# Kernel tuning notes

Measured on AMD Instinct MI355X. Metric: run time of the kernel, lower is better.

## Reference

```python
"""One inference step of a 4-layer hybrid diffusion / flow-matching backbone.
The same weights serve two groups of requests:
  (i)  context pass: x_prompt (BATCH, SEQ, D_MODEL) context tokens, modulated by the
       learned constant c_ctx (D_MODEL,), reading only context tokens (no positions).
  (ii) denoising step: x_sample (DEC_BATCH, DEC_SEQ, D_MODEL) latent tokens on a grid of
       width GRID_W, modulated by c (DEC_BATCH, D_MODEL), reading all latent tokens plus the
       cached per-layer context tensors of PAST_LEN context tokens.
Layer i uses token mixer (i mod 3): 0 = windowed GQA with sink logits, 1 = multi-head latent
attention, 2 = bidirectional gated linear attention; every layer is followed by a squared-ReLU
MLP. adaLN (shift, scale, gate) around both sub-layers, RMSNorm pre-norm, final RMSNorm.

Cache / state inputs (leading dim DEC_BATCH) and returned new_state (leading dim BATCH, with
SEQ in place of PAST_LEN):
  cache_win_k     (DEC_BATCH, N_WIN, PAST_LEN, WIN_KV_HEADS, WIN_HEAD_DIM)
  cache_win_v     (DEC_BATCH, N_WIN, PAST_LEN, WIN_KV_HEADS, WIN_HEAD_DIM)
  cache_mla_ckv   (DEC_BATCH, N_MLA, PAST_LEN, MLA_KV_RANK)
  cache_mla_krope (DEC_BATCH, N_MLA, PAST_LEN, MLA_ROPE)
  state_gla_fwd   (DEC_BATCH, N_GLA, GLA_HEADS, GLA_DK, GLA_DV)
  state_gla_bwd   (DEC_BATCH, N_GLA, GLA_HEADS, GLA_DK, GLA_DV)
Returned tuple:
  (y_prompt (BATCH, SEQ, D_MODEL), y_sample (DEC_BATCH, DEC_SEQ, D_MODEL),
   new_win_k, new_win_v (BATCH, N_WIN, SEQ, WIN_KV_HEADS, WIN_HEAD_DIM),
   new_mla_ckv (BATCH, N_MLA, SEQ, MLA_KV_RANK), new_mla_krope (BATCH, N_MLA, SEQ, MLA_ROPE),
   new_gla_fwd, new_gla_bwd (BATCH, N_GLA, GLA_HEADS, GLA_DK, GLA_DV))
"""
import jax
import jax.numpy as jnp
from jax import lax

D_MODEL = 2048
BATCH = 32
SEQ = 256
DEPTH = 4
DEC_BATCH = 2
DEC_SEQ = 4096
PAST_LEN = 512

GRID_W = 64
N_MIXERS = 3
N_WIN = (DEPTH + 2) // 3
N_MLA = (DEPTH + 1) // 3
N_GLA = DEPTH // 3
Q_BLOCK = 128
EPS = 1e-6
ROPE_BASE = 10000.0
NEG = -1e30
WIN_HEADS = 16
WIN_KV_HEADS = 4
WIN_GROUP = WIN_HEADS // WIN_KV_HEADS
WIN_HEAD_DIM = D_MODEL // WIN_HEADS
WINDOW = 128
MLA_HEADS = 16
MLA_Q_RANK = 512
MLA_KV_RANK = 256
MLA_NOPE = 128
MLA_ROPE = 64
MLA_V = 128
MLA_SCALE = (MLA_NOPE + MLA_ROPE) ** -0.5
GLA_HEADS = 4
GLA_DK = D_MODEL // 2 // GLA_HEADS
GLA_DV = D_MODEL // GLA_HEADS
GLA_GATE_RANK = 16
GLA_TAU = 16.0
GLA_CHUNK = 64
FFN_HIDDEN = 4 * D_MODEL


def rmsnorm(x, g):
    xf = x.astype(jnp.float32)
    y = xf * lax.rsqrt(jnp.mean(xf * xf, axis=-1, keepdims=True) + EPS)
    return (y * g.astype(jnp.float32)).astype(x.dtype)


def modulation(cond, w, b):
    m = jax.nn.silu(cond) @ w + b
    return jnp.split(m[..., None, :], 6, axis=-1)


def modulate(x, g, shift, scale):
    return rmsnorm(x, g) * (1 + scale) + shift


def grid_positions(n_tokens):
    rows = n_tokens // GRID_W
    row = jnp.repeat(jnp.arange(rows, dtype=jnp.int32), GRID_W)
    col = jnp.tile(jnp.arange(GRID_W, dtype=jnp.int32), rows)
    return row, col


def rope_1d(x, pos):
    half = x.shape[-1] // 2
    inv_freq = ROPE_BASE ** (-jnp.arange(half, dtype=jnp.float32) / half)
    ang = pos.astype(jnp.float32)[:, None] * inv_freq[None, :]
    cos = jnp.cos(ang)[None, :, None, :]
    sin = jnp.sin(ang)[None, :, None, :]
    xf = x.astype(jnp.float32)
    x1, x2 = xf[..., :half], xf[..., half:]
    return jnp.concatenate([x1 * cos - x2 * sin, x2 * cos + x1 * sin], axis=-1).astype(x.dtype)


def axial_rope(x):
    row, col = grid_positions(x.shape[1])
    r = x.shape[-1] // 2
    return jnp.concatenate([rope_1d(x[..., :r], row), rope_1d(x[..., r:], col)], axis=-1)


def attn_core(q, k, v, valid, sink):
    s = jnp.einsum('bqhgd,bkhd->bhgqk', q, k, preferred_element_type=jnp.float32)
    if valid is not None:
        s = jnp.where(valid, s, NEG)
    if sink is not None:
        sk = jnp.broadcast_to(sink.astype(jnp.float32)[None, :, :, None, None], s.shape[:-1] + (1,))
        p = jax.nn.softmax(jnp.concatenate([s, sk], axis=-1), axis=-1)[..., :-1]
    else:
        p = jax.nn.softmax(s, axis=-1)
    return jnp.einsum('bhgqk,bkhe->bqhge', p.astype(v.dtype), v)


def dense_attention(q, k, v, sink):
    B, Lq = q.shape[:2]
    nb = Lq // Q_BLOCK
    qb = jnp.moveaxis(q.reshape((B, nb, Q_BLOCK) + q.shape[2:]), 1, 0)
    ob = lax.map(lambda qq: attn_core(qq, k, v, None, sink), qb)
    return jnp.moveaxis(ob, 0, 1).reshape((B, Lq) + ob.shape[3:])


def window_attention(q, k, v, k_ctx, v_ctx, sink):
    B, L = q.shape[:2]
    nb = L // Q_BLOCK
    Lc = k_ctx.shape[1]
    pad = ((0, 0), (Q_BLOCK, Q_BLOCK), (0, 0), (0, 0))
    kp, vp = jnp.pad(k, pad), jnp.pad(v, pad)
    qi = jnp.arange(Q_BLOCK)[:, None]
    kj = jnp.arange(3 * Q_BLOCK)[None, :] - Q_BLOCK
    rel_ok = jnp.abs(kj - qi) <= WINDOW
    ctx_ok = jnp.ones((Q_BLOCK, Lc), dtype=bool)

    def one_block(n):
        start = n * Q_BLOCK
        qq = lax.dynamic_slice_in_dim(q, start, Q_BLOCK, axis=1)
        kk = lax.dynamic_slice_in_dim(kp, start, 3 * Q_BLOCK, axis=1)
        vv = lax.dynamic_slice_in_dim(vp, start, 3 * Q_BLOCK, axis=1)
        key_pos = start + kj
        valid = rel_ok & (key_pos >= 0) & (key_pos < L)
        valid = jnp.concatenate([ctx_ok, valid], axis=1)
        return attn_core(qq, jnp.concatenate([k_ctx, kk], axis=1),
                         jnp.concatenate([v_ctx, vv], axis=1), valid, sink)

    ob = lax.map(one_block, jnp.arange(nb))
    return jnp.moveaxis(ob, 0, 1).reshape((B, L) + ob.shape[3:])


def win_qkv(h, w_qkv):
    B, L, _ = h.shape
    qkv = h @ w_qkv
    nq = WIN_HEADS * WIN_HEAD_DIM
    nkv = WIN_KV_HEADS * WIN_HEAD_DIM
    q = qkv[..., :nq].reshape(B, L, WIN_HEADS, WIN_HEAD_DIM)
    k = qkv[..., nq:nq + nkv].reshape(B, L, WIN_KV_HEADS, WIN_HEAD_DIM)
    v = qkv[..., nq + nkv:].reshape(B, L, WIN_KV_HEADS, WIN_HEAD_DIM)
    return q, k, v


def win_group(q):
    B, L = q.shape[:2]
    return (q * WIN_HEAD_DIM ** -0.5).reshape(B, L, WIN_KV_HEADS, WIN_GROUP, WIN_HEAD_DIM)


def win_context(h, w_qkv, sink, w_o):
    B, L, _ = h.shape
    q, k, v = win_qkv(h, w_qkv)
    o = dense_attention(win_group(q), k, v, sink.reshape(WIN_KV_HEADS, WIN_GROUP))
    return o.reshape(B, L, -1) @ w_o, k, v


def win_latent(h, k_ctx, v_ctx, w_qkv, sink, w_o):
    B, L, _ = h.shape
    q, k, v = win_qkv(h, w_qkv)
    q, k = axial_rope(q), axial_rope(k)
    o = window_attention(win_group(q), k, v, k_ctx, v_ctx, sink.reshape(WIN_KV_HEADS, WIN_GROUP))
    return o.reshape(B, L, -1) @ w_o


def mla_down(h, w_down, q_norm, kv_norm, w_uq):
    B, L, _ = h.shape
    d = h @ w_down
    cq = rmsnorm(d[..., :MLA_Q_RANK], q_norm)
    ckv = rmsnorm(d[..., MLA_Q_RANK:MLA_Q_RANK + MLA_KV_RANK], kv_norm)
    k_rope = d[..., MLA_Q_RANK + MLA_KV_RANK:]
    q = (cq @ w_uq).reshape(B, L, MLA_HEADS, MLA_NOPE + MLA_ROPE)
    return q, ckv, k_rope


def mla_expand(ckv, k_rope, w_ukv):
    B, L, _ = ckv.shape
    kv = (ckv @ w_ukv).reshape(B, L, MLA_HEADS, MLA_NOPE + MLA_V)
    k = jnp.concatenate([kv[..., :MLA_NOPE],
                         jnp.broadcast_to(k_rope[:, :, None, :], (B, L, MLA_HEADS, MLA_ROPE))], axis=-1)
    return k, kv[..., MLA_NOPE:]


def mla_attend(q, k, v, w_o):
    B, L = q.shape[:2]
    o = dense_attention((q * MLA_SCALE)[:, :, :, None, :], k, v, None)
    return o.reshape(B, L, -1) @ w_o


def mla_context(h, w_down, q_norm, w_uq, kv_norm, w_ukv, w_o):
    q, ckv, k_rope = mla_down(h, w_down, q_norm, kv_norm, w_uq)
    k, v = mla_expand(ckv, k_rope, w_ukv)
    return mla_attend(q, k, v, w_o), ckv, k_rope


def mla_latent(h, ckv_ctx, krope_ctx, w_down, q_norm, w_uq, kv_norm, w_ukv, w_o):
    q, ckv, k_rope = mla_down(h, w_down, q_norm, kv_norm, w_uq)
    q = jnp.concatenate([q[..., :MLA_NOPE], axial_rope(q[..., MLA_NOPE:])], axis=-1)
    k_rope = axial_rope(k_rope[:, :, None, :])[:, :, 0, :]
    k_c, v_c = mla_expand(ckv_ctx, krope_ctx, w_ukv)
    k_l, v_l = mla_expand(ckv, k_rope, w_ukv)
    return mla_attend(q, jnp.concatenate([k_c, k_l], axis=1), jnp.concatenate([v_c, v_l], axis=1), w_o)


def gla_log_gate(h, wa1, wa2, ba):
    z = (h @ wa1) @ wa2 + ba
    return jax.nn.log_sigmoid(z.astype(jnp.float32)) / GLA_TAU


def gla_chunk_scan(q, k, v, g, s0):
    B, H, L, _ = q.shape
    n = L // GLA_CHUNK

    def to_chunks(t):
        return jnp.moveaxis(t.reshape(B, H, n, GLA_CHUNK, t.shape[-1]), 2, 0)

    tri = jnp.tril(jnp.ones((GLA_CHUNK, GLA_CHUNK), dtype=bool))

    def step(s, inp):
        qc, kc, vc, gc = inp
        qc, kc, vc = qc.astype(jnp.float32), kc.astype(jnp.float32), vc.astype(jnp.float32)
        b = lax.cumsum(gc.astype(jnp.float32), axis=2)
        b_last = b[:, :, -1:, :]
        q_t = qc * jnp.exp(b)
        k_t = kc * jnp.exp(-b)
        a = jnp.where(tri, jnp.einsum('bhid,bhjd->bhij', q_t, k_t), 0.0)
        o = jnp.einsum('bhij,bhje->bhie', a, vc) + jnp.einsum('bhid,bhde->bhie', q_t, s)
        k_dec = kc * jnp.exp(b_last - b)
        s_new = jnp.exp(b_last)[:, :, 0, :, None] * s + jnp.einsum('bhjd,bhje->bhde', k_dec, vc)
        return s_new, o

    s_fin, o = lax.scan(step, s0.astype(jnp.float32), (to_chunks(q), to_chunks(k), to_chunks(v), to_chunks(g)))
    o = jnp.moveaxis(o, 0, 2).reshape(B, H, L, v.shape[-1])
    return o.astype(v.dtype), s_fin.astype(v.dtype)


def gla_mixer(h, s_f0, s_b0, w_in, wa1, wa2, ba, norm_g, w_o):
    B, L, _ = h.shape
    p = h @ w_in
    nk = GLA_HEADS * GLA_DK
    nv = GLA_HEADS * GLA_DV

    def heads(t, d):
        return t.reshape(B, L, GLA_HEADS, d).transpose(0, 2, 1, 3)

    q = heads(p[..., :nk], GLA_DK) * GLA_DK ** -0.5
    k = heads(p[..., nk:2 * nk], GLA_DK)
    v = heads(p[..., 2 * nk:2 * nk + nv], GLA_DV)
    r = p[..., 2 * nk + nv:]
    g_f = heads(gla_log_gate(h, wa1[0], wa2[0], ba[0]), GLA_DK)
    g_b = heads(gla_log_gate(h, wa1[1], wa2[1], ba[1]), GLA_DK)
    o_f, s_f = gla_chunk_scan(q, k, v, g_f, s_f0)
    flip = lambda t: jnp.flip(t, axis=2)
    o_b, s_b = gla_chunk_scan(flip(q), flip(k), flip(v), flip(g_b), s_b0)
    o = (o_f + flip(o_b)).transpose(0, 2, 1, 3)
    o = rmsnorm(o, norm_g).reshape(B, L, nv) * jax.nn.silu(r)
    return o @ w_o, s_f, s_b


def sqrelu_ffn(h, w1, w2):
    return jnp.square(jax.nn.relu(h @ w1)) @ w2


def setup_inputs(seed: int = 0) -> dict:
    key = jax.random.key(seed)
    ks = jax.random.split(key, 32)

    def nrm(k, shape, s):
        return jax.random.normal(k, shape, jnp.float32) * s

    def gain(k, shape):
        return 1.0 + nrm(k, shape, 0.02)

    D = D_MODEL
    return {
        'x_prompt': nrm(ks[0], (BATCH, SEQ, D), 1.0),
        'x_sample': nrm(ks[1], (DEC_BATCH, DEC_SEQ, D), 1.0),
        'c': nrm(ks[2], (DEC_BATCH, D), 1.0),
        'cache_win_k': nrm(ks[3], (DEC_BATCH, N_WIN, PAST_LEN, WIN_KV_HEADS, WIN_HEAD_DIM), 1.0),
        'cache_win_v': nrm(ks[4], (DEC_BATCH, N_WIN, PAST_LEN, WIN_KV_HEADS, WIN_HEAD_DIM), 1.0),
        'cache_mla_ckv': nrm(ks[5], (DEC_BATCH, N_MLA, PAST_LEN, MLA_KV_RANK), 1.0),
        'cache_mla_krope': nrm(ks[6], (DEC_BATCH, N_MLA, PAST_LEN, MLA_ROPE), 1.0),
        'state_gla_fwd': nrm(ks[7], (DEC_BATCH, N_GLA, GLA_HEADS, GLA_DK, GLA_DV), 1.0),
        'state_gla_bwd': nrm(ks[8], (DEC_BATCH, N_GLA, GLA_HEADS, GLA_DK, GLA_DV), 1.0),
        'c_ctx': nrm(ks[9], (D,), 1.0),
        'ada_w': nrm(ks[10], (DEPTH, D, 6 * D), 0.5 * D ** -0.5),
        'ada_b': nrm(ks[11], (DEPTH, 6 * D), 0.02),
        'norm_g': gain(ks[12], (DEPTH, 2, D)),
        'win_wqkv': nrm(ks[13], (N_WIN, D, (WIN_HEADS + 2 * WIN_KV_HEADS) * WIN_HEAD_DIM), D ** -0.5),
        'win_sink': nrm(ks[14], (N_WIN, WIN_HEADS), 0.5),
        'win_wo': nrm(ks[15], (N_WIN, WIN_HEADS * WIN_HEAD_DIM, D), (WIN_HEADS * WIN_HEAD_DIM) ** -0.5),
        'mla_wdown': nrm(ks[16], (N_MLA, D, MLA_Q_RANK + MLA_KV_RANK + MLA_ROPE), D ** -0.5),
        'mla_q_norm': gain(ks[17], (N_MLA, MLA_Q_RANK)),
        'mla_wuq': nrm(ks[18], (N_MLA, MLA_Q_RANK, MLA_HEADS * (MLA_NOPE + MLA_ROPE)), MLA_Q_RANK ** -0.5),
        'mla_kv_norm': gain(ks[19], (N_MLA, MLA_KV_RANK)),
        'mla_wukv': nrm(ks[20], (N_MLA, MLA_KV_RANK, MLA_HEADS * (MLA_NOPE + MLA_V)), MLA_KV_RANK ** -0.5),
        'mla_wo': nrm(ks[21], (N_MLA, MLA_HEADS * MLA_V, D), (MLA_HEADS * MLA_V) ** -0.5),
        'gla_win': nrm(ks[22], (N_GLA, D, 2 * GLA_HEADS * GLA_DK + 2 * GLA_HEADS * GLA_DV), D ** -0.5),
        'gla_wa1': nrm(ks[23], (N_GLA, 2, D, GLA_GATE_RANK), D ** -0.5),
        'gla_wa2': nrm(ks[24], (N_GLA, 2, GLA_GATE_RANK, GLA_HEADS * GLA_DK), GLA_GATE_RANK ** -0.5),
        'gla_ba': nrm(ks[25], (N_GLA, 2, GLA_HEADS * GLA_DK), 0.1),
        'gla_norm': gain(ks[26], (N_GLA, GLA_DV)),
        'gla_wo': nrm(ks[27], (N_GLA, GLA_HEADS * GLA_DV, D), (GLA_HEADS * GLA_DV) ** -0.5),
        'ffn_w1': nrm(ks[28], (DEPTH, D, FFN_HIDDEN), D ** -0.5),
        'ffn_w2': nrm(ks[29], (DEPTH, FFN_HIDDEN, D), FFN_HIDDEN ** -0.5),
        'final_norm': gain(ks[30], (D,)),
    }


def reference(x_prompt, x_sample, c, cache_win_k, cache_win_v, cache_mla_ckv, cache_mla_krope,
              state_gla_fwd, state_gla_bwd, c_ctx, ada_w, ada_b, norm_g, win_wqkv, win_sink, win_wo,
              mla_wdown, mla_q_norm, mla_wuq, mla_kv_norm, mla_wukv, mla_wo, gla_win, gla_wa1,
              gla_wa2, gla_ba, gla_norm, gla_wo, ffn_w1, ffn_w2, final_norm):
    xp, xs = x_prompt, x_sample
    wk, wv, mc, mr, gf, gb = [], [], [], [], [], []
    for i in range(DEPTH):
        kind, j = i % N_MIXERS, i // N_MIXERS
        p_sh1, p_sc1, p_g1, p_sh2, p_sc2, p_g2 = modulation(c_ctx, ada_w[i], ada_b[i])
        s_sh1, s_sc1, s_g1, s_sh2, s_sc2, s_g2 = modulation(c, ada_w[i], ada_b[i])
        hp = modulate(xp, norm_g[i, 0], p_sh1, p_sc1)
        hs = modulate(xs, norm_g[i, 0], s_sh1, s_sc1)
        if kind == 0:
            yp, kc, vc = win_context(hp, win_wqkv[j], win_sink[j], win_wo[j])
            ys = win_latent(hs, cache_win_k[:, j], cache_win_v[:, j], win_wqkv[j], win_sink[j], win_wo[j])
            wk.append(kc)
            wv.append(vc)
        elif kind == 1:
            yp, ckv, kr = mla_context(hp, mla_wdown[j], mla_q_norm[j], mla_wuq[j], mla_kv_norm[j],
                                      mla_wukv[j], mla_wo[j])
            ys = mla_latent(hs, cache_mla_ckv[:, j], cache_mla_krope[:, j], mla_wdown[j], mla_q_norm[j],
                            mla_wuq[j], mla_kv_norm[j], mla_wukv[j], mla_wo[j])
            mc.append(ckv)
            mr.append(kr)
        else:
            zeros = jnp.zeros((xp.shape[0], GLA_HEADS, GLA_DK, GLA_DV), jnp.float32)
            yp, sf, sb = gla_mixer(hp, zeros, zeros, gla_win[j], gla_wa1[j], gla_wa2[j], gla_ba[j],
                                   gla_norm[j], gla_wo[j])
            ys, _, _ = gla_mixer(hs, state_gla_fwd[:, j], state_gla_bwd[:, j], gla_win[j], gla_wa1[j],
                                 gla_wa2[j], gla_ba[j], gla_norm[j], gla_wo[j])
            gf.append(sf)
            gb.append(sb)
        xp = xp + p_g1 * yp
        xs = xs + s_g1 * ys
        xp = xp + p_g2 * sqrelu_ffn(modulate(xp, norm_g[i, 1], p_sh2, p_sc2), ffn_w1[i], ffn_w2[i])
        xs = xs + s_g2 * sqrelu_ffn(modulate(xs, norm_g[i, 1], s_sh2, s_sc2), ffn_w1[i], ffn_w2[i])
    y_prompt = rmsnorm(xp, final_norm)
    y_sample = rmsnorm(xs, final_norm)
    new_win_k = jnp.stack(wk, axis=1)
    new_win_v = jnp.stack(wv, axis=1)
    new_mla_ckv = jnp.stack(mc, axis=1)
    new_mla_krope = jnp.stack(mr, axis=1)
    new_gla_fwd = jnp.stack(gf, axis=1)
    new_gla_bwd = jnp.stack(gb, axis=1)
    return (y_prompt, y_sample, new_win_k, new_win_v, new_mla_ckv, new_mla_krope, new_gla_fwd, new_gla_bwd)
```

## Files before the change

kernel.hip:

```cpp
#include <hip/hip_runtime.h>
#include <cstdio>
#include <cstdint>
namespace pg8 {
#define PG8_LAS __attribute__((address_space(3)))
typedef unsigned short bf16_t;
typedef short bf16x8 __attribute__((ext_vector_type(8)));
typedef float f32x4 __attribute__((ext_vector_type(4)));
typedef unsigned u32x4 __attribute__((ext_vector_type(4)));
constexpr int BM = 256, BK = 64, HALF = 128, HTB = HALF * BK * 2  , STAGE_BYTES = 8 * HTB, NXCD = 8, WGM = 8;

__host__ __device__ __forceinline__ int lds_byte(int r, int c) { const int st = (r >> 4) * 2 + (c >> 5), rr = r & 15, cc = c & 31, ob = rr * 64 + cc * 2; return st * 1024 + (ob ^ (((ob >> 9) & 1) << 5)); }
__host__ __device__ __forceinline__ void stage_rc(int b, int& R, int& C) { const int st = b / 1024, sb = b % 1024, swz = sb ^ (((sb >> 9) & 1) << 5); R = (st >> 1) * 16 + swz / 64; C = (st & 1) * 32 + (swz % 64) / 2; }
__host__ __device__ __forceinline__ int perm32(int rho) { const int n = rho >> 4, i = rho & 15; return 8 * (i >> 2) + 4 * n + (i & 3); }

struct Unit { int pm, pn; };
struct Gemm { const bf16_t* A; const bf16_t* Bt; int M, N, K; };

struct StaticOrder {
    int nM, nN, nwg, G, c;
    __host__ __device__ void init(int M, int N, int G_, int c_) { nM = M / BM; nN = N / BM; nwg = nM * nN; G = G_; c = c_; }
    __host__ __device__ bool next(int i, Unit& u) const {
        const long L = (long)i * G + c; if (L >= nwg) return false;
        int wgid = (int)L; { const int q = nwg / NXCD, r = nwg % NXCD, xcd = wgid % NXCD, off = wgid / NXCD; wgid = (xcd < r ? xcd * (q + 1) : r * (q + 1) + (xcd - r) * q) + off; }
        const int nig = WGM * nN, gid = wgid / nig, fm = gid * WGM, gsz = (nM - fm) < WGM ? (nM - fm) : WGM;
        u.pm = fm + ((wgid % nig) % gsz); u.pn = (wgid % nig) / gsz; return true;
    }
    __device__ __forceinline__ void a_ready(const Unit&) const {}
    __device__ __forceinline__ void done(const Unit&) const {}
};
__device__ __forceinline__ unsigned cvt_pk_bf16(float lo, float hi) { unsigned r; asm volatile("v_cvt_pk_bf16_f32 %0, %1, %2" : "=v"(r) : "v"(lo), "v"(hi)); return r; }
typedef float f32x2 __attribute__((ext_vector_type(2)));
template <class Epi, class Sched, bool ALIGN_EPI = false, bool SP2 = false>
__device__ __forceinline__ void gemm_phase(PG8_LAS unsigned char* lds, const Gemm g, const Sched& S, const Epi& E) {
    const int tid = threadIdx.x, wid = __builtin_amdgcn_readfirstlane(tid >> 6), lane = tid & 63, wr = wid >> 2, wc = wid & 3, fr = lane & 15, fq = lane >> 4;
    const int K = g.K, nt = K / BK;
    unsigned voffA[2], voffB[2];
#pragma unroll
    for (int i = 0; i < 2; ++i) { int R, C; stage_rc(tid * 16 + i * 8192, R, C); const int Rb = Epi::PERM ? ((R & ~31) + perm32(R & 31)) : R;
        voffA[i] = (unsigned)(R * K + C) * 2u; voffB[i] = (unsigned)(Rb * K + C) * 2u; }
    const size_t kstep = (size_t)(BK * 2);
    const size_t hstep = (size_t)HALF * K * 2;
    const size_t tstep = 2 * hstep;
    const unsigned ldsw = (unsigned)wid * 1024u;
    const int aoff = lds_byte(wr * 64 + fr, fq * 8), boff = lds_byte(wc * 32 + fr, fq * 8);
#define PG8_SA(b, h) (((b) * 2 + (h)) * HTB)
#define PG8_SB(b, h) ((4 + (b) * 2 + (h)) * HTB)
#define PG8_STAGE(bufoff, gbase, voff) do { _Pragma("unroll") for (int _i = 0; _i < 2; ++_i) \
        __builtin_amdgcn_global_load_lds((const unsigned*)((const char*)(gbase) + (voff)[_i]), (PG8_LAS unsigned*)(lds + (bufoff) + ldsw + _i * 8192), 16, 0, 0); } while (0)
#define PG8_LDA(dst, b, h) do { _Pragma("unroll") for (int m = 0; m < 4; ++m) _Pragma("unroll") for (int k = 0; k < 2; ++k) dst[m][k] = *(const PG8_LAS bf16x8*)(lds + PG8_SA(b, h) + aoff + m * 2048 + k * 1024); } while (0)
#define PG8_LDB(dst, b, h) do { _Pragma("unroll") for (int n = 0; n < 2; ++n) _Pragma("unroll") for (int k = 0; k < 2; ++k) dst[n][k] = *(const PG8_LAS bf16x8*)(lds + PG8_SB(b, h) + boff + n * 2048 + k * 1024); } while (0)
#define PG8_MMA(ai, bj, At, Bt) do { __builtin_amdgcn_s_setprio(1); _Pragma("unroll") for (int m = 0; m < 4; ++m) _Pragma("unroll") for (int n = 0; n < 2; ++n) _Pragma("unroll") for (int k = 0; k < 2; ++k) \
        acc[ai][bj][m][n] = __builtin_amdgcn_mfma_f32_16x16x32_bf16(Bt[n][k], At[m][k], acc[ai][bj][m][n], 0, 0, 0); __builtin_amdgcn_s_setprio(0); } while (0)
#define PG8_WAIT_V(n) asm volatile("s_waitcnt vmcnt(" #n ")" ::: "memory")
#define PG8_WAIT_L(n) asm volatile("s_waitcnt lgkmcnt(" #n ")" ::: "memory")
#define PG8_BAR __builtin_amdgcn_s_barrier()
#define PG8_SCHED __builtin_amdgcn_sched_barrier(0)
    Unit cur, nxt; int ui = 0;
    if (!S.next(0, cur)) return;
    f32x4 acc[2][2][4][2];
#pragma unroll
    for (int a = 0; a < 2; ++a)
#pragma unroll
        for (int b = 0; b < 2; ++b)
#pragma unroll
            for (int m = 0; m < 4; ++m)
#pragma unroll
                for (int n = 0; n < 2; ++n) acc[a][b][m][n] = (f32x4){0.f, 0.f, 0.f, 0.f};
    bf16x8 At[4][2], B0[2][2], B1[2][2];
    const char* cA = (const char*)g.A + (size_t)cur.pm * tstep; const char* cB = (const char*)g.Bt + (size_t)cur.pn * tstep;
    S.a_ready(cur);
    if constexpr (SP2) {
        PG8_STAGE(PG8_SB(0, 0), cB, voffB); PG8_STAGE(PG8_SB(0, 1), cB + hstep, voffB); PG8_STAGE(PG8_SA(0, 0), cA, voffA); PG8_STAGE(PG8_SA(0, 1), cA + hstep, voffA);
        if (wr == 1) PG8_BAR;
        PG8_WAIT_V(2); PG8_BAR;
        PG8_STAGE(PG8_SB(1, 0), cB + kstep, voffB); PG8_STAGE(PG8_SA(1, 0), cA + kstep, voffA); PG8_STAGE(PG8_SB(1, 1), cB + hstep + kstep, voffB);
        PG8_WAIT_V(6); PG8_BAR;
    } else {
        PG8_STAGE(PG8_SB(0, 0), cB, voffB); PG8_STAGE(PG8_SA(0, 0), cA, voffA); PG8_STAGE(PG8_SB(0, 1), cB + hstep, voffB); PG8_STAGE(PG8_SA(0, 1), cA + hstep, voffA);
        if (wr == 1) PG8_BAR;
        PG8_WAIT_V(4); PG8_BAR;
        PG8_STAGE(PG8_SB(1, 0), cB + kstep, voffB); PG8_STAGE(PG8_SA(1, 0), cA + kstep, voffA); PG8_STAGE(PG8_SB(1, 1), cB + hstep + kstep, voffB);
        PG8_WAIT_V(6); PG8_BAR;
    }
    for (;;) {
        const bool has_next = S.next(ui + 1, nxt);
        const char* nA = has_next ? (const char*)g.A + (size_t)nxt.pm * tstep : cA; const char* nB = has_next ? (const char*)g.Bt + (size_t)nxt.pn * tstep : cB;
        for (int t = 0; t < nt; t += 2) {
            const bool last = (t == nt - 2);
            const char* a1 = cA + (size_t)(t + 1) * kstep;
            const char* a2 = last ? nA : cA + (size_t)(t + 2) * kstep; const char* b2 = last ? nB : cB + (size_t)(t + 2) * kstep;
            const char* a3 = a2 + kstep; const char* b3 = b2 + kstep;
            if (last && has_next) S.a_ready(nxt);
            if constexpr (SP2) {
            PG8_LDB(B0, 0, 0); PG8_LDB(B1, 0, 1); PG8_SCHED; PG8_LDA(At, 0, 0); PG8_STAGE(PG8_SA(1, 1), a1 + hstep, voffA);
            PG8_WAIT_V(8); PG8_WAIT_L(0); PG8_BAR; PG8_MMA(0, 0, At, B0); PG8_MMA(0, 1, At, B1); PG8_BAR; PG8_SCHED;
            PG8_LDA(At, 0, 1); PG8_STAGE(PG8_SB(0, 0), b2, voffB); PG8_STAGE(PG8_SB(0, 1), b2 + hstep, voffB); PG8_STAGE(PG8_SA(0, 0), a2, voffA);
            PG8_WAIT_V(8); PG8_WAIT_L(0); PG8_BAR; PG8_MMA(1, 0, At, B0); PG8_MMA(1, 1, At, B1); PG8_BAR; PG8_SCHED;
            PG8_LDB(B0, 1, 0); PG8_LDB(B1, 1, 1); PG8_SCHED; PG8_LDA(At, 1, 0); PG8_STAGE(PG8_SA(0, 1), a2 + hstep, voffA);
            PG8_WAIT_V(8); PG8_WAIT_L(0); PG8_BAR; PG8_MMA(0, 0, At, B0); PG8_MMA(0, 1, At, B1); PG8_BAR; PG8_SCHED;
            PG8_LDA(At, 1, 1); PG8_STAGE(PG8_SB(1, 0), b3, voffB); PG8_STAGE(PG8_SB(1, 1), b3 + hstep, voffB); PG8_STAGE(PG8_SA(1, 0), a3, voffA);
            PG8_WAIT_V(8); PG8_WAIT_L(0); PG8_BAR; PG8_MMA(1, 0, At, B0); PG8_MMA(1, 1, At, B1); PG8_BAR; PG8_SCHED;
            } else {
            PG8_LDB(B0, 0, 0); PG8_SCHED; PG8_LDA(At, 0, 0); PG8_STAGE(PG8_SA(1, 1), a1 + hstep, voffA);
            PG8_WAIT_L(8); PG8_BAR; PG8_WAIT_L(0); PG8_MMA(0, 0, At, B0); PG8_BAR; PG8_SCHED;
            PG8_LDB(B1, 0, 1); PG8_STAGE(PG8_SB(0, 0), b2, voffB);
            PG8_BAR; PG8_WAIT_L(0); PG8_MMA(0, 1, At, B1); PG8_BAR;
            PG8_LDA(At, 0, 1); PG8_STAGE(PG8_SA(0, 0), a2, voffA);
            PG8_BAR; PG8_WAIT_L(0); PG8_MMA(1, 0, At, B0); PG8_BAR; PG8_SCHED;
            PG8_STAGE(PG8_SB(0, 1), b2 + hstep, voffB);
            PG8_WAIT_V(6); PG8_BAR; PG8_MMA(1, 1, At, B1); PG8_BAR;
            PG8_LDB(B0, 1, 0); PG8_SCHED; PG8_LDA(At, 1, 0); PG8_STAGE(PG8_SA(0, 1), a2 + hstep, voffA);
            PG8_WAIT_L(8); PG8_BAR; PG8_WAIT_L(0); PG8_MMA(0, 0, At, B0); PG8_BAR; PG8_SCHED;
            PG8_LDB(B1, 1, 1); PG8_STAGE(PG8_SB(1, 0), b3, voffB);
            PG8_BAR; PG8_WAIT_L(0); PG8_MMA(0, 1, At, B1); PG8_BAR;
            PG8_LDA(At, 1, 1); PG8_STAGE(PG8_SA(1, 0), a3, voffA);
            PG8_BAR; PG8_WAIT_L(0); PG8_MMA(1, 0, At, B0); PG8_BAR; PG8_SCHED;
            PG8_STAGE(PG8_SB(1, 1), b3 + hstep, voffB);
            PG8_WAIT_V(6); PG8_BAR; PG8_MMA(1, 1, At, B1); PG8_BAR;
            }
        }
        if constexpr (ALIGN_EPI) { if (wr == 0) PG8_BAR; }
        if constexpr (!Epi::AFTER_DRAIN) { E(acc, cur, wr, wc, fr, fq); S.done(cur); }
        if (!has_next) break;
#pragma unroll
        for (int a = 0; a < 2; ++a)
#pragma unroll
            for (int b = 0; b < 2; ++b)
#pragma unroll
                for (int m = 0; m < 4; ++m)
#pragma unroll
                    for (int n = 0; n < 2; ++n) acc[a][b][m][n] = (f32x4){0.f, 0.f, 0.f, 0.f};
        cur = nxt; cA = nA; cB = nB; ++ui;
        if constexpr (ALIGN_EPI) { if (wr == 1) PG8_BAR; }
    }
    PG8_WAIT_V(0);
    if constexpr (!ALIGN_EPI) { if (wr == 0) PG8_BAR; }
    PG8_BAR;
    if constexpr (Epi::AFTER_DRAIN) { E.fused(acc, cur, wr, wc, fr, fq, lds, wid, lane); S.done(cur); }
#undef PG8_SA
#undef PG8_SB
#undef PG8_STAGE
#undef PG8_LDA
#undef PG8_LDB
#undef PG8_MMA
#undef PG8_WAIT_V
#undef PG8_WAIT_L
#undef PG8_BAR
#undef PG8_SCHED
}
}

#define GAS __attribute__((address_space(1)))
#define LAS __attribute__((address_space(3)))
typedef unsigned short bf16;
typedef unsigned v4u __attribute__((ext_vector_type(4)));
typedef unsigned v2u __attribute__((ext_vector_type(2)));
typedef float f32x4 __attribute__((ext_vector_type(4)));
typedef float f32x2 __attribute__((ext_vector_type(2)));
typedef float f32x16 __attribute__((ext_vector_type(16)));
typedef short bf16x8 __attribute__((ext_vector_type(8)));
typedef short s16x4 __attribute__((ext_vector_type(4)));
typedef GAS unsigned gu32;
#define RLX_AGENT __ATOMIC_RELAXED, __HIP_MEMORY_SCOPE_AGENT
#define LDS_WAIT() asm volatile("s_waitcnt lgkmcnt(0)" ::: "memory")
#define VM_WAIT() asm volatile("s_waitcnt vmcnt(0)" ::: "memory")
#define SBAR() __builtin_amdgcn_sched_barrier(0)
__device__ __forceinline__ unsigned f2bf(float f) { unsigned u = __builtin_bit_cast(unsigned, f); return (u + 0x7fffu + ((u >> 16) & 1u)) >> 16; }
__device__ __forceinline__ unsigned pk2(float lo, float hi) { return f2bf(lo) | (f2bf(hi) << 16); }
__device__ __forceinline__ float bf2f(unsigned short b) { return __builtin_bit_cast(float, (unsigned)b << 16); }
__device__ __forceinline__ unsigned cvtpk(float lo, float hi) { unsigned r; asm volatile("v_cvt_pk_bf16_f32 %0, %1, %2" : "=v"(r) : "v"(lo), "v"(hi)); return r; }
__device__ __forceinline__ float wave_sum(float v) {
#pragma unroll
    for (int o = 1; o < 64; o <<= 1) v += __shfl_xor(v, o);
    return v;
}
#define XB_TMO      128
#define XB_XCNT(j)  (256  + 64 * (j))
#define XB_XSUB(j)  (1280 + 64 * (j))
#define XB_XGEN(j)  (2304 + 64 * (j))
#define XB_TOP      3328
#define XB_TOPGEN   3392
#define XCD_BAR_WORDS 3456
#define XB_SPIN_CAP (1u << 18)

__device__ __forceinline__ unsigned xb_ld(unsigned* p)              { return __hip_atomic_load(p, __ATOMIC_RELAXED, __HIP_MEMORY_SCOPE_AGENT); }
__device__ __forceinline__ unsigned xb_add(unsigned* p, unsigned v) { return __hip_atomic_fetch_add(p, v, __ATOMIC_RELAXED, __HIP_MEMORY_SCOPE_AGENT); }
__device__ __forceinline__ unsigned xb_xcc_id() { return (unsigned)__builtin_amdgcn_s_getreg((3 << 11) | 20) & 0xFu; }
#define XB_SPIN(cond, bar) do { unsigned _sp = 0; while (cond) { __builtin_amdgcn_s_sleep(1); \
    if ((++_sp & 255u) == 0u) { if (xb_ld(&(bar)[XB_TMO])) break; if (_sp > XB_SPIN_CAP) { atomicAdd(&(bar)[XB_TMO], 1u); break; } } } } while (0)

struct XcdBarrier {
    unsigned* bar; unsigned x;
    volatile LAS unsigned* st;
};

__device__ __forceinline__ XcdBarrier xcd_barrier_post(unsigned* bar, volatile LAS unsigned* st) {
    XcdBarrier b; b.bar = bar; b.x = xb_xcc_id(); b.st = st;
    if (threadIdx.x == 0) (void)xb_add(&bar[XB_XCNT(b.x)], 1u);
    return b;
}
__device__ __forceinline__ void xcd_barrier_complete(unsigned* bar, unsigned x, unsigned& nloc, unsigned& nx) {
    const unsigned G = gridDim.x * gridDim.y * gridDim.z;
    unsigned sum, cnt, mine, sp = 0u;
    for (;;) {
        sum = 0u; cnt = 0u; mine = 0u;
#pragma unroll
        for (unsigned j = 0; j < 16; ++j) { const unsigned c = xb_ld(&bar[XB_XCNT(j)]); sum += c; cnt += (c > 0u) ? 1u : 0u; mine = (j == x) ? c : mine; }
        if (sum == G) break;
        __builtin_amdgcn_s_sleep(1);
        if ((++sp & 255u) == 0u) { if (xb_ld(&bar[XB_TMO])) break; if (sp > XB_SPIN_CAP) { atomicAdd(&bar[XB_TMO], 1u); break; } }
    }
    nloc = mine > 0u ? mine : 1u; nx = cnt > 0u ? cnt : 1u;
}

__device__ __forceinline__ void xcd_barrier(const XcdBarrier& b) {
    asm volatile("s_waitcnt vmcnt(0)" ::: "memory");
    __syncthreads();
    if (threadIdx.x == 0) {
        unsigned* bar = b.bar;
        __builtin_amdgcn_s_waitcnt(0);
        unsigned nloc = b.st[0], nx = b.st[1];
        if (nloc == 0u) { xcd_barrier_complete(bar, b.x, nloc, nx); b.st[0] = nloc; b.st[1] = nx; }
        const unsigned old = xb_add(&bar[XB_XSUB(b.x)], 1u);
        const unsigned gen = old / nloc;
        if (old + 1u == (gen + 1u) * nloc) {
            __builtin_amdgcn_fence(__ATOMIC_RELEASE, "agent");
            asm volatile("s_waitcnt vmcnt(0)" ::: "memory");
            const unsigned og = xb_add(&bar[XB_TOP], 1u);
            const unsigned tg = og / nx;
            if (og + 1u == (tg + 1u) * nx) xb_add(&bar[XB_TOPGEN], 1u);
            else XB_SPIN(xb_ld(&bar[XB_TOPGEN]) == tg, bar);
            __builtin_amdgcn_fence(__ATOMIC_ACQUIRE, "agent");
            xb_add(&bar[XB_XGEN(b.x)], 1u);
            asm volatile("s_waitcnt vmcnt(0)" ::: "memory");
        } else {
            XB_SPIN(xb_ld(&bar[XB_XGEN(b.x)]) == gen, bar);
            __builtin_amdgcn_fence(__ATOMIC_ACQUIRE, "agent");
            asm volatile("s_waitcnt vmcnt(0)" ::: "memory");
        }
    }
    __syncthreads();
}

constexpr int NWAVES = 8;
constexpr int DM = 2048, MTOK = 16384, MP = 8192, FFH = 8192;
constexpr float EPS = 1e-6f;
constexpr size_t MiB = 1u << 20;
constexpr size_t WS_CTL = 0, CTL_ZERO_BYTES = 1 * MiB;
constexpr size_t WS_MOD = 1 * MiB;
constexpr size_t WS_TABW = 2 * MiB;
constexpr size_t WS_TABM = 2 * MiB + 65536;
constexpr size_t WS_W1T = 4 * MiB;
constexpr size_t WS_W2T = 132 * MiB;
constexpr size_t WS_WQKVT = 260 * MiB;
constexpr size_t WS_WWOT = 284 * MiB;
constexpr size_t WS_MWDT = 300 * MiB;
constexpr size_t WS_MWUQT = 304 * MiB;
constexpr size_t WS_MWUKVT = 307 * MiB;
constexpr size_t WS_MWOT = 309 * MiB;
constexpr size_t WS_GWINT = 317 * MiB;
constexpr size_t WS_GWOT = 342 * MiB;
constexpr size_t WS_CTXK = 350 * MiB;
constexpr size_t WS_CTXV = 352 * MiB;
constexpr size_t WS_X = 354 * MiB;
constexpr size_t WS_H = 482 * MiB;
constexpr size_t WS_AO = 546 * MiB;
constexpr size_t WS_SCR = 610 * MiB;
constexpr size_t WS_HID = WS_SCR;
constexpr size_t WS_WQ = WS_SCR, WS_WK = WS_SCR + 64 * MiB, WS_WV = WS_SCR + 80 * MiB;
constexpr size_t WS_MD = WS_SCR, WS_MCQ = WS_SCR + 64 * MiB, WS_MCKV = WS_SCR + 80 * MiB, WS_MKR = WS_SCR + 89 * MiB, WS_MQ = WS_SCR + 92 * MiB, WS_MKN = WS_SCR + 188 * MiB, WS_MV = WS_SCR + 256 * MiB;
constexpr size_t WS_GQ = WS_SCR, WS_GK = WS_SCR + 32 * MiB, WS_GV = WS_SCR + 64 * MiB, WS_GR = WS_SCR + 128 * MiB, WS_GU = WS_SCR + 192 * MiB,
                 WS_GQT = WS_SCR + 194 * MiB, WS_GKD = WS_SCR + 258 * MiB, WS_GAM = WS_SCR + 322 * MiB, WS_GDEC = WS_SCR + 338 * MiB, WS_GOF = WS_SCR + 340 * MiB, WS_GOB = WS_SCR + 468 * MiB;
constexpr size_t WS_END = WS_SCR + 596 * MiB;
constexpr size_t O_YP = 0, O_YS = 16777216, O_WK = 33554432, O_WV = 41943040, O_CKV = 50331648, O_KR = 52428800, O_GF = 52953088, O_GB = 69730304, O_END = 86507520;
constexpr int CW_BAR = 4096;
constexpr int RING_BYTES = 131072, MISC_OFF = 135168 + 320, LDS_BYTES = 147456;

struct Args {
    const float* in[32]; float* out; unsigned char* ws; int ph_lo, ph_hi, li, pad; unsigned long long rep_mask; int rep_n, pad2;
};
enum { I_XP = 0, I_XS, I_C, I_CWK, I_CWV, I_CCKV, I_CKR, I_SGF, I_SGB, I_CCTX, I_ADAW, I_ADAB, I_NORMG, I_WQKV, I_SINK, I_WWO, I_MWD, I_MQN, I_MWUQ, I_MKVN, I_MWUKV, I_MWO,
       I_GWIN, I_GWA1, I_GWA2, I_GBA, I_GNORM, I_GWO, I_W1, I_W2, I_FNORM };

__device__ __forceinline__ int cond_of_pm(int pm) { return pm < 32 ? 0 : (pm >> 4) - 1; }

struct EpiResid {
    static constexpr bool PERM = true, AFTER_DRAIN = false;
    const float* xp; const float* xs; float* X; const float* gate; int first;
    __device__ __forceinline__ void operator()(const pg8::f32x4 (&acc)[2][2][4][2], const pg8::Unit& u, int wr, int wc, int fr, int fq) const {
        const int row0 = u.pm * 256 + wr * 64 + fr, col0 = u.pn * 256 + wc * 32 + 8 * fq;
        const float* gp = gate + (size_t)cond_of_pm(u.pm) * 12288 + col0;
        f32x4 gv[2][2];
#pragma unroll
        for (int bj = 0; bj < 2; ++bj)
#pragma unroll
            for (int n = 0; n < 2; ++n) gv[bj][n] = *(const f32x4*)(gp + bj * 128 + 4 * n);
#pragma unroll
        for (int ai = 0; ai < 2; ++ai)
#pragma unroll
            for (int m = 0; m < 4; ++m) {
                const int row = row0 + ai * 128 + m * 16;
                const float* sp = first ? (row < MP ? xp + (size_t)row * DM : xs + (size_t)(row - MP) * DM) : X + (size_t)row * DM;
                float* dp = X + (size_t)row * DM;
#pragma unroll
                for (int bj = 0; bj < 2; ++bj)
#pragma unroll
                    for (int n = 0; n < 2; ++n) {
                        const int c = col0 + bj * 128 + 4 * n;
                        const f32x4 xv = *(const f32x4*)(sp + c);
                        *(f32x4*)(dp + c) = xv + gv[bj][n] * acc[ai][bj][m][n];
                    }
            }
    }
};

struct EpiRelu2 {
    static constexpr bool PERM = true, AFTER_DRAIN = false;
    bf16* O; int ldc;
    __device__ __forceinline__ void operator()(const pg8::f32x4 (&acc)[2][2][4][2], const pg8::Unit& u, int wr, int wc, int fr, int fq) const {
        const int row0 = u.pm * 256 + wr * 64 + fr, col0 = u.pn * 256 + wc * 32 + 8 * fq;
#pragma unroll
        for (int ai = 0; ai < 2; ++ai)
#pragma unroll
            for (int m = 0; m < 4; ++m) {
                bf16* rp = O + (size_t)(row0 + ai * 128 + m * 16) * ldc + col0;
#pragma unroll
                for (int bj = 0; bj < 2; ++bj) {
                    f32x4 a = acc[ai][bj][m][0], b = acc[ai][bj][m][1];
                    a = __builtin_elementwise_max(a, (f32x4){0.f, 0.f, 0.f, 0.f}); b = __builtin_elementwise_max(b, (f32x4){0.f, 0.f, 0.f, 0.f});
                    a = a * a; b = b * b;
                    v4u w; w.x = cvtpk(a[0], a[1]); w.y = cvtpk(a[2], a[3]); w.z = cvtpk(b[0], b[1]); w.w = cvtpk(b[2], b[3]);
                    *(v4u*)(rp + bj * 128) = w;
                }
            }
    }
};

struct EpiF32 {
    static constexpr bool PERM = true, AFTER_DRAIN = false;
    float* O; int ldc;
    __device__ __forceinline__ void operator()(const pg8::f32x4 (&acc)[2][2][4][2], const pg8::Unit& u, int wr, int wc, int fr, int fq) const {
        const int row0 = u.pm * 256 + wr * 64 + fr, col0 = u.pn * 256 + wc * 32 + 8 * fq;
#pragma unroll
        for (int ai = 0; ai < 2; ++ai)
#pragma unroll
            for (int m = 0; m < 4; ++m) {
                float* rp = O + (size_t)(row0 + ai * 128 + m * 16) * ldc + col0;
#pragma unroll
                for (int bj = 0; bj < 2; ++bj) { *(f32x4*)(rp + bj * 128) = acc[ai][bj][m][0]; *(f32x4*)(rp + bj * 128 + 4) = acc[ai][bj][m][1]; }
            }
    }
};

__device__ __forceinline__ v4u pack8(const f32x4& a, const f32x4& b) { v4u w; w.x = cvtpk(a[0], a[1]); w.y = cvtpk(a[2], a[3]); w.z = cvtpk(b[0], b[1]); w.w = cvtpk(b[2], b[3]); return w; }

struct EpiQkvWin {
    static constexpr bool PERM = true, AFTER_DRAIN = false;
    bf16 *Q, *K, *V; float* outk; float* outv; int j; const f32x2* tab;
    __device__ __forceinline__ void operator()(const pg8::f32x4 (&acc)[2][2][4][2], const pg8::Unit& u, int wr, int wc, int fr, int fq) const {
        const int row0 = u.pm * 256 + wr * 64 + fr, cl = wc * 32 + 8 * fq;
        const int pn = u.pn; const bool sample = u.pm >= 32;
        const int ug = 4 * wc + fq, idx0 = (ug & 7) * 4, d1 = (ug < 8 ? 0 : 64) + idx0;
#pragma unroll
        for (int ai = 0; ai < 2; ++ai)
#pragma unroll
            for (int m = 0; m < 4; ++m) {
                const int row = row0 + ai * 128 + m * 16;
                f32x4 cs0 = {1.f, 0.f, 1.f, 0.f}, cs1 = {1.f, 0.f, 1.f, 0.f};
                if (sample && pn < 10) { const int t = row & 4095, pos = (ug < 8) ? (t >> 6) : (t & 63); const f32x4* tp = (const f32x4*)(tab + pos * 32 + idx0); cs0 = tp[0]; cs1 = tp[1]; }
#pragma unroll
                for (int bj = 0; bj < 2; ++bj) {
                    f32x4 a = acc[ai][bj][m][0], b = acc[ai][bj][m][1];
                    if (pn < 10) {
                        if (sample) {
                            const f32x4 co = {cs0[0], cs0[2], cs1[0], cs1[2]}, si = {cs0[1], cs0[3], cs1[1], cs1[3]};
                            const f32x4 na = a * co - b * si, nb = b * co + a * si; a = na; b = nb;
                        }
                        if (pn < 8) { *(v4u*)(Q + (size_t)row * 2048 + pn * 256 + bj * 128 + cl) = pack8(a, b); }
                        else {
                            const int kvh = (pn - 8) * 2 + bj;
                            *(v4u*)(K + (size_t)row * 512 + kvh * 128 + cl) = pack8(a, b);
                            if (!sample) { float* op = outk + ((size_t)(u.pm * 2 + j) * 256 + (row & 255)) * 512 + kvh * 128 + d1; *(f32x4*)op = a; *(f32x4*)(op + 32) = b; }
                        }
                    } else {
                        const int kvh = (pn - 10) * 2 + bj;
                        *(v4u*)(V + (size_t)row * 512 + kvh * 128 + cl) = pack8(a, b);
                        if (!sample) { float* op = outv + ((size_t)(u.pm * 2 + j) * 256 + (row & 255)) * 512 + kvh * 128 + cl; *(f32x4*)op = a; *(f32x4*)(op + 4) = b; }
                    }
                }
            }
    }
};

struct EpiMlaQ {
    static constexpr bool PERM = true, AFTER_DRAIN = false;
    bf16* Q; const f32x2* tab;
    __device__ __forceinline__ void operator()(const pg8::f32x4 (&acc)[2][2][4][2], const pg8::Unit& u, int wr, int wc, int fr, int fq) const {
        const int row0 = u.pm * 256 + wr * 64 + fr, col0 = u.pn * 256 + wc * 32 + 8 * fq;
        const bool sample = u.pm >= 32;
#pragma unroll
        for (int bj = 0; bj < 2; ++bj) {
            const int c0 = col0 + bj * 128, p0 = c0 % 192; const bool isr = p0 >= 128; const int ug = isr ? ((p0 - 128) >> 3) : 0, idx0 = (ug & 3) * 4;
#pragma unroll
            for (int ai = 0; ai < 2; ++ai)
#pragma unroll
                for (int m = 0; m < 4; ++m) {
                    const int row = row0 + ai * 128 + m * 16;
                    f32x4 a = acc[ai][bj][m][0], b = acc[ai][bj][m][1];
                    if (sample) {
                        const int t = row & 4095, pos = (ug < 4) ? (t >> 6) : (t & 63); const f32x4* tp = (const f32x4*)(tab + pos * 16 + idx0); const f32x4 cs0 = tp[0], cs1 = tp[1];
                        const f32x4 co = {cs0[0], cs0[2], cs1[0], cs1[2]}, si = {cs0[1], cs0[3], cs1[1], cs1[3]};
                        const f32x4 na = a * co - b * si, nb = b * co + a * si;
                        if (isr) { a = na; b = nb; }
                    }
                    *(v4u*)(Q + (size_t)row * 3072 + c0) = pack8(a, b);
                }
        }
    }
};

struct EpiMlaKV {
    static constexpr bool PERM = true, AFTER_DRAIN = false;
    bf16 *KN, *V;
    __device__ __forceinline__ void operator()(const pg8::f32x4 (&acc)[2][2][4][2], const pg8::Unit& u, int wr, int wc, int fr, int fq) const {
        const int row0 = u.pm * 256 + wr * 64 + fr, cl = u.pn * 128 + wc * 32 + 8 * fq;
#pragma unroll
        for (int ai = 0; ai < 2; ++ai)
#pragma unroll
            for (int m = 0; m < 4; ++m) {
                const size_t ro = (size_t)(row0 + ai * 128 + m * 16) * 2048 + cl;
                *(v4u*)(KN + ro) = pack8(acc[ai][0][m][0], acc[ai][0][m][1]);
                *(v4u*)(V + ro) = pack8(acc[ai][1][m][0], acc[ai][1][m][1]);
            }
    }
};

struct EpiGlaIn {
    static constexpr bool PERM = true, AFTER_DRAIN = false;
    bf16 *q, *k, *v, *r; float* uo;
    __device__ __forceinline__ void operator()(const pg8::f32x4 (&acc)[2][2][4][2], const pg8::Unit& u, int wr, int wc, int fr, int fq) const {
        const int row0 = u.pm * 256 + wr * 64 + fr, cl = wc * 32 + 8 * fq; const int pn = u.pn;
#pragma unroll
        for (int ai = 0; ai < 2; ++ai)
#pragma unroll
            for (int m = 0; m < 4; ++m) {
                const int row = row0 + ai * 128 + m * 16;
#pragma unroll
                for (int bj = 0; bj < 2; ++bj) {
                    f32x4 a = acc[ai][bj][m][0], b = acc[ai][bj][m][1];
                    const int c = pn * 256 + bj * 128 + cl;
                    if (pn < 4) { a = a * 0.0625f; b = b * 0.0625f; *(v4u*)(q + (size_t)row * 1024 + c) = pack8(a, b); }
                    else if (pn < 8) { *(v4u*)(k + (size_t)row * 1024 + (c - 1024)) = pack8(a, b); }
                    else if (pn < 16) { *(v4u*)(v + (size_t)row * 2048 + (c - 2048)) = pack8(a, b); }
                    else if (pn < 24) { *(v4u*)(r + (size_t)row * 2048 + (c - 4096)) = pack8(a, b); }
                    else if (bj == 0 && wc == 0) { float* op = uo + (size_t)row * 32 + 8 * fq; *(f32x4*)op = a; *(f32x4*)(op + 4) = b; }
                }
            }
    }
};

struct Frame {
    LAS unsigned char* lds; unsigned char* ldsg;
    int tid, lane, wave, G, bx;
    const float* const* in; float* out; unsigned char* ws;
};
#define WSP(T, off) ((T*)(F.ws + (off)))

__device__ __forceinline__ int perm_win(int p) { const int u = p >> 3, v = p & 7; return (u < 8 ? 0 : 64) + (u & 7) * 4 + (v & 3) + ((v & 4) ? 32 : 0); }
__device__ __forceinline__ int perm_mla(int p) { const int u = p >> 3, v = p & 7; return (u < 4 ? 0 : 32) + (u & 3) * 4 + (v & 3) + ((v & 4) ? 16 : 0); }
__device__ __forceinline__ int srcmap(int mode, int n) {
    if (mode == 1) { if (n >= 2560) return n; return (n & ~127) + perm_win(n & 127); }
    if (mode == 2) { if (n < 768) return n; if (n >= 832) return -1; return 768 + perm_mla(n - 768); }
    if (mode == 3) { const int hh = n / 192, p = n - hh * 192; if (p < 128) return n; return hh * 192 + 128 + perm_mla(p - 128); }
    return n;
}
__device__ __forceinline__ void tr_item(const float* W, int K, int Nsrc, int nblk, bf16* WT, int mode, LAS float* scr, int item, int lane) {
    const int kb = item / nblk, nb = item - kb * nblk, k0 = 64 * kb, n0 = 64 * nb;
    const int ln = (lane & 15) * 4, lk = lane >> 4;
    const int sc = srcmap(mode, n0 + ln);
    f32x4 v[16];
    const float* Wp = W + (size_t)(k0 + lk) * Nsrc + (sc >= 0 ? sc : 0);
#pragma unroll
    for (int i = 0; i < 16; ++i) v[i] = sc >= 0 ? *(const f32x4*)(Wp + (size_t)(4 * i) * Nsrc) : (f32x4){0.f, 0.f, 0.f, 0.f};
#pragma unroll
    for (int i = 0; i < 16; ++i) { LAS float* d = scr + (4 * i + lk) * 65 + ln; d[0] = v[i][0]; d[1] = v[i][1]; d[2] = v[i][2]; d[3] = v[i][3]; }
    LDS_WAIT(); asm volatile("" ::: "memory");
    const int c = lane & 7;
#pragma unroll
    for (int jj = 0; jj < 8; ++jj) { const int n = (lane >> 3) + 8 * jj; const LAS float* s = scr + (8 * c) * 65 + n;
        v4u o; o.x = pk2(s[0 * 65], s[1 * 65]); o.y = pk2(s[2 * 65], s[3 * 65]); o.z = pk2(s[4 * 65], s[5 * 65]); o.w = pk2(s[6 * 65], s[7 * 65]);
        *(GAS v4u*)(WT + (size_t)(n0 + n) * K + k0 + 8 * c) = o; }
    LDS_WAIT(); asm volatile("" ::: "memory");
}

__device__ __forceinline__ void p0_prologue(Frame& F) {
    const int tid = F.tid, lane = F.lane, wave = F.wave;
    for (int it = F.bx; it < 192; it += F.G) {
        const int l = it / 48, nb = it - l * 48;
        LAS float* sl = (LAS float*)F.lds; LAS float* red = sl + 3 * 2048;
        for (int e = tid; e < 3 * 2048; e += 512) { const int c = e >> 11, k = e & 2047; const float v = (c == 0) ? F.in[I_CCTX][k] : F.in[I_C][(c - 1) * 2048 + k]; sl[e] = v / (1.f + __expf(-v)); }
        __syncthreads();
        const float* Wp = F.in[I_ADAW] + ((size_t)l * 2048 + wave * 256) * 12288 + nb * 256 + lane * 4;
        f32x4 a0 = {0.f, 0.f, 0.f, 0.f}, a1 = a0, a2 = a0;
        for (int k = 0; k < 256; k += 8) {
            f32x4 w[8];
#pragma unroll
            for (int jj = 0; jj < 8; ++jj) w[jj] = *(const f32x4*)(Wp + (size_t)(k + jj) * 12288);
#pragma unroll
            for (int jj = 0; jj < 8; ++jj) { const int kk = wave * 256 + k + jj; a0 += w[jj] * sl[kk]; a1 += w[jj] * sl[2048 + kk]; a2 += w[jj] * sl[4096 + kk]; }
        }
        *(LAS f32x4*)(red + (wave * 3 + 0) * 256 + lane * 4) = a0; *(LAS f32x4*)(red + (wave * 3 + 1) * 256 + lane * 4) = a1; *(LAS f32x4*)(red + (wave * 3 + 2) * 256 + lane * 4) = a2;
        __syncthreads();
        for (int e = tid; e < 768; e += 512) { const int c = e >> 8, n = e & 255; float s = F.in[I_ADAB][l * 12288 + nb * 256 + n];
#pragma unroll
            for (int w8 = 0; w8 < 8; ++w8) s += red[(w8 * 3 + c) * 256 + n];
            WSP(float, WS_MOD)[(size_t)(l * 3 + c) * 12288 + nb * 256 + n] = s; }
        __syncthreads();
    }
    if (F.bx == F.G - 1) {
        for (int e = tid; e < 64 * 32; e += 512) { const int pos = e >> 5, i = e & 31; const float inv = exp2f(-(float)i * (13.287712379549449f / 32.f)); const float ang = (float)pos * inv;
            WSP(f32x2, WS_TABW)[e] = (f32x2){cosf(ang), sinf(ang)}; }
        for (int e = tid; e < 64 * 16; e += 512) { const int pos = e >> 4, i = e & 15; const float inv = exp2f(-(float)i * (13.287712379549449f / 16.f)); const float ang = (float)pos * inv;
            WSP(f32x2, WS_TABM)[e] = (f32x2){cosf(ang), sinf(ang)}; }
    }
    const int gt = F.bx * 512 + tid, NGT = F.G * 512;
    for (int e = gt; e < 2 * 2 * 512 * 512; e += NGT) {
        const int c = e & 511, pos = (e >> 9) & 511, b = (e >> 18) & 1, jj = e >> 19;
        const size_t sbase = (((size_t)b * 2 + jj) * 512 + pos) * 512;
        WSP(bf16, WS_CTXK)[e] = (bf16)f2bf(F.in[I_CWK][sbase + (c & ~127) + perm_win(c & 127)]);
        WSP(bf16, WS_CTXV)[e] = (bf16)f2bf(F.in[I_CWV][sbase + c]);
    }
    for (int e = gt; e < 256 * 2048; e += NGT) { const int n = e >> 11, k = e & 2047; float v = 0.f; if (n < 32) v = F.in[I_GWA1][((size_t)(n >> 4) * 2048 + k) * 16 + (n & 15)];
        WSP(bf16, WS_GWINT)[(size_t)(6144 + n) * 2048 + k] = (bf16)f2bf(v); }
    LAS float* scr = (LAS float*)(F.lds + wave * 16640);
    constexpr int C_W1 = 32 * 128, C_W2 = 128 * 32, C_QKV = 32 * 48, C_WO = 32 * 32, C_MWD = 32 * 16, C_MUQ = 8 * 48, C_MUKV = 4 * 64, C_GWIN = 32 * 96;
    constexpr int NITEMS = 4 * C_W1 + 4 * C_W2 + 2 * C_QKV + 2 * C_WO + C_MWD + C_MUQ + C_MUKV + C_WO + C_GWIN + C_WO;
    const bool bal = (F.G == 256); constexpr int NA = 19, NITA = 256 * NWAVES * NA;
    const int gw = F.bx * NWAVES + wave, NGW = F.G * NWAVES;
    const int nmine = bal ? (NA + (F.bx >= 192 ? (NITEMS - NITA - ((F.bx - 192) * NWAVES + wave) + 511) / 512 : 0)) : (NITEMS - gw + NGW - 1) / NGW;
    for (int q = 0; q < nmine; ++q) {
        const int it = bal ? (q < NA ? gw + q * NGW : NITA + ((F.bx - 192) * NWAVES + wave) + (q - NA) * 512) : gw + q * NGW;
        int r = it;
        if (r < 4 * C_W1) { const int l = r / C_W1; r -= l * C_W1; tr_item(F.in[I_W1] + (size_t)l * 2048 * 8192, 2048, 8192, 128, WSP(bf16, WS_W1T) + (size_t)l * 8192 * 2048, 0, scr, r, lane); continue; } r -= 4 * C_W1;
        if (r < 4 * C_W2) { const int l = r / C_W2; r -= l * C_W2; tr_item(F.in[I_W2] + (size_t)l * 8192 * 2048, 8192, 2048, 32, WSP(bf16, WS_W2T) + (size_t)l * 2048 * 8192, 0, scr, r, lane); continue; } r -= 4 * C_W2;
        if (r < 2 * C_QKV) { const int l = r / C_QKV; r -= l * C_QKV; tr_item(F.in[I_WQKV] + (size_t)l * 2048 * 3072, 2048, 3072, 48, WSP(bf16, WS_WQKVT) + (size_t)l * 3072 * 2048, 1, scr, r, lane); continue; } r -= 2 * C_QKV;
        if (r < 2 * C_WO) { const int l = r / C_WO; r -= l * C_WO; tr_item(F.in[I_WWO] + (size_t)l * 2048 * 2048, 2048, 2048, 32, WSP(bf16, WS_WWOT) + (size_t)l * 2048 * 2048, 0, scr, r, lane); continue; } r -= 2 * C_WO;
        if (r < C_MWD) { tr_item(F.in[I_MWD], 2048, 832, 16, WSP(bf16, WS_MWDT), 2, scr, r, lane); continue; } r -= C_MWD;
        if (r < C_MUQ) { tr_item(F.in[I_MWUQ], 512, 3072, 48, WSP(bf16, WS_MWUQT), 3, scr, r, lane); continue; } r -= C_MUQ;
        if (r < C_MUKV) { tr_item(F.in[I_MWUKV], 256, 4096, 64, WSP(bf16, WS_MWUKVT), 0, scr, r, lane); continue; } r -= C_MUKV;
        if (r < C_WO) { tr_item(F.in[I_MWO], 2048, 2048, 32, WSP(bf16, WS_MWOT), 0, scr, r, lane); continue; } r -= C_WO;
        if (r < C_GWIN) { tr_item(F.in[I_GWIN], 2048, 6144, 96, WSP(bf16, WS_GWINT), 0, scr, r, lane); continue; } r -= C_GWIN;
        tr_item(F.in[I_GWO], 2048, 2048, 32, WSP(bf16, WS_GWOT), 0, scr, r, lane);
    }
}

__device__ __forceinline__ const float* x_row(Frame& F, int L, int row) {
    return L == 0 ? (row < MP ? F.in[I_XP] + (size_t)row * DM : F.in[I_XS] + (size_t)(row - MP) * DM) : WSP(float, WS_X) + (size_t)row * DM;
}
__device__ __forceinline__ void mod_phase(Frame& F, int L, int which, int first) {
    const int gw = F.bx * NWAVES + F.wave, NGW = F.G * NWAVES, lane = F.lane;
    for (int rb = gw; rb < MTOK / 8; rb += NGW) {
        const int row0 = rb * 8, cond = row0 < MP ? 0 : (row0 >> 12) - 1;
        const float* mv = WSP(float, WS_MOD) + (size_t)(L * 3 + cond) * 12288 + (which ? 3 * 2048 : 0);
        const float* g = F.in[I_NORMG] + (size_t)(L * 2 + which) * 2048;
        f32x4 a[8], s[8];
#pragma unroll
        for (int jj = 0; jj < 8; ++jj) { const int col = 4 * lane + 256 * jj; const f32x4 gv = *(const f32x4*)(g + col), sc = *(const f32x4*)(mv + 2048 + col); s[jj] = *(const f32x4*)(mv + col); a[jj] = gv * (sc + 1.f); }
        for (int r = 0; r < 8; ++r) {
            const int row = row0 + r; const float* xr = x_row(F, first ? 0 : 1, row);
            f32x4 v[8]; float ss = 0.f;
#pragma unroll
            for (int jj = 0; jj < 8; ++jj) { v[jj] = *(const f32x4*)(xr + 4 * lane + 256 * jj); ss += (v[jj][0] * v[jj][0] + v[jj][1] * v[jj][1]) + (v[jj][2] * v[jj][2] + v[jj][3] * v[jj][3]); }
            const float rstd = rsqrtf(wave_sum(ss) * (1.f / 2048.f) + EPS);
            bf16* hr = WSP(bf16, WS_H) + (size_t)row * DM;
#pragma unroll
            for (int jj = 0; jj < 8; ++jj) { const f32x4 y = v[jj] * rstd * a[jj] + s[jj]; v2u w; w.x = cvtpk(y[0], y[1]); w.y = cvtpk(y[2], y[3]); *(v2u*)(hr + 4 * lane + 256 * jj) = w; }
        }
    }
}
__device__ __forceinline__ void final_phase(Frame& F) {
    const int gw = F.bx * NWAVES + F.wave, NGW = F.G * NWAVES, lane = F.lane;
    const float* g = F.in[I_FNORM];
    for (int row = gw; row < MTOK; row += NGW) {
        const float* xr = WSP(float, WS_X) + (size_t)row * DM;
        f32x4 v[8]; float ss = 0.f;
#pragma unroll
        for (int jj = 0; jj < 8; ++jj) { v[jj] = *(const f32x4*)(xr + 4 * lane + 256 * jj); ss += (v[jj][0] * v[jj][0] + v[jj][1] * v[jj][1]) + (v[jj][2] * v[jj][2] + v[jj][3] * v[jj][3]); }
        const float rstd = rsqrtf(wave_sum(ss) * (1.f / 2048.f) + EPS);
        float* orow = F.out + (size_t)row * DM;
#pragma unroll
        for (int jj = 0; jj < 8; ++jj) { const int col = 4 * lane + 256 * jj; *(f32x4*)(orow + col) = v[jj] * rstd * *(const f32x4*)(g + col); }
    }
}

namespace att {
constexpr int QBLK = 32, KVBLK = 64;
constexpr int SHM_V = 16384, SHM_K = 16384, SHM_KR = 8192;
constexpr int OFF_V = 0, OFF_K = 2 * SHM_V, OFF_KR = 2 * SHM_V + 2 * SHM_K, OFF_WS = OFF_KR + 2 * SHM_KR, OFF_QR = OFF_WS + NWAVES * 64 * 4, LDS_ATT = OFF_QR + NWAVES * 4096;
#define KSWZ(row, colB) ((row) * 256 + ((colB) ^ (((row) & 7) << 4)))
#define KRSWZ(row, chunk) ((row) * 128 + ((((chunk) ^ ((row) >> 1)) & 7) << 4))
__device__ __forceinline__ int crow(int r, int hi) { return (r & 3) + 8 * (r >> 2) + 4 * hi; }
template <int DQK> struct Cst { static constexpr float SCALE = DQK == 128 ? 0.088388347648318440f : 0.072168783648703220f; static constexpr float C = SCALE * 1.4426950408889634f; };
constexpr float THR = 8.f;

template <int DQK>
__device__ __forceinline__ void partialSM(f32x16& p0, f32x16& p1, float& m_reg, float& mn, float& alpha) {
    constexpr float C = Cst<DQK>::C, SCALE = Cst<DQK>::SCALE;
    float pmax = p0[0];
#pragma unroll
    for (int r = 1; r < 16; ++r) pmax = fmaxf(pmax, p0[r]);
#pragma unroll
    for (int r = 0; r < 16; ++r) pmax = fmaxf(pmax, p1[r]);
    { auto rr = __builtin_amdgcn_permlane32_swap(__float_as_uint(pmax), __float_as_uint(pmax), false, false);
      pmax = fmaxf(__uint_as_float(rr[0]), __uint_as_float(rr[1])); }
    if (__builtin_expect(__all(pmax - m_reg <= THR / SCALE), 1)) { mn = m_reg; alpha = 1.f; }
    else { mn = fmaxf(m_reg, pmax); alpha = __builtin_amdgcn_exp2f((m_reg - mn) * C); m_reg = mn; }
    const float mnC = -mn * C;
#pragma unroll
    for (int r = 0; r < 16; ++r) p0[r] = __builtin_amdgcn_exp2f(fmaf(p0[r], C, mnC));
#pragma unroll
    for (int r = 0; r < 16; ++r) p1[r] = __builtin_amdgcn_exp2f(fmaf(p1[r], C, mnC));
}
__device__ __forceinline__ void finishSM(f32x16& p0, f32x16& p1, float alpha, float& l_reg, bf16x8& pa0, bf16x8& pa1, bf16x8& pa2, bf16x8& pa3) {
    float ps = 0;
#pragma unroll
    for (int r = 0; r < 16; ++r) ps += p0[r];
#pragma unroll
    for (int r = 0; r < 16; ++r) ps += p1[r];
    { auto rr = __builtin_amdgcn_permlane32_swap(__float_as_uint(ps), __float_as_uint(ps), false, false);
      ps = __uint_as_float(rr[0]) + __uint_as_float(rr[1]); }
    l_reg = l_reg * alpha + ps;
#define PK4(P, BASE, OUT) do { unsigned a0 = cvtpk(P[BASE + 0], P[BASE + 1]), a1 = cvtpk(P[BASE + 2], P[BASE + 3]);   \
    unsigned b0 = cvtpk(P[BASE + 4], P[BASE + 5]), b1 = cvtpk(P[BASE + 6], P[BASE + 7]);                              \
    auto r0 = __builtin_amdgcn_permlane32_swap(a0, b0, false, false); auto r1 = __builtin_amdgcn_permlane32_swap(a1, b1, false, false); \
    v4u w = {r0[0], r1[0], r0[1], r1[1]}; OUT = *reinterpret_cast<bf16x8*>(&w); } while (0)
    PK4(p0, 0, pa0); PK4(p0, 8, pa1); PK4(p1, 0, pa2); PK4(p1, 8, pa3);
#undef PK4
}
__device__ __forceinline__ int v_st(int k, int c) { const int kk = (k & ~0xC) | ((k & 4) << 1) | ((k & 8) >> 1); return ((kk >> 3) * 4 + (c >> 5)) * 512 + ((kk & 7) * 32 + (c & 31)) * 2; }
__device__ __forceinline__ int v_rd_base(int lane) { return ((lane & 3) << 3) | (((lane >> 2) & 3) << 6) | (((lane >> 4) & 1) << 5) | (((lane >> 5) & 1) << 8); }
constexpr int v_rd_off(int d0, int ks, int half) { return d0 * 512 + ks * 4096 + half * 2048; }
template <int OFF> __device__ __forceinline__ s16x4 tr_read(int vb) {
    s16x4 r; asm volatile("ds_read_b64_tr_b16 %0, %1 offset:%2" : "=&v"(r) : "v"(vb), "i"(OFF) : "memory"); return r;
}
template <int D0> __device__ __forceinline__ void pv_one(f32x16& od, int vb, bf16x8 pa0, bf16x8 pa1, bf16x8 pa2, bf16x8 pa3) {
    const s16x4 l0 = tr_read<v_rd_off(D0, 0, 0)>(vb), h0 = tr_read<v_rd_off(D0, 0, 1)>(vb), l1 = tr_read<v_rd_off(D0, 1, 0)>(vb), h1 = tr_read<v_rd_off(D0, 1, 1)>(vb);
    const s16x4 l2 = tr_read<v_rd_off(D0, 2, 0)>(vb), h2 = tr_read<v_rd_off(D0, 2, 1)>(vb), l3 = tr_read<v_rd_off(D0, 3, 0)>(vb), h3 = tr_read<v_rd_off(D0, 3, 1)>(vb);
    asm volatile("s_waitcnt lgkmcnt(0)" ::: "memory"); SBAR();
#define PKV(L, H) (bf16x8){L[0], L[1], L[2], L[3], H[0], H[1], H[2], H[3]}
    od = __builtin_amdgcn_mfma_f32_32x32x16_bf16(pa0, PKV(l0, h0), od, 0, 0, 0);
    od = __builtin_amdgcn_mfma_f32_32x32x16_bf16(pa1, PKV(l1, h1), od, 0, 0, 0);
    od = __builtin_amdgcn_mfma_f32_32x32x16_bf16(pa2, PKV(l2, h2), od, 0, 0, 0);
    od = __builtin_amdgcn_mfma_f32_32x32x16_bf16(pa3, PKV(l3, h3), od, 0, 0, 0);
#undef PKV
}

template <int DQK, bool MASKED>
__device__ __forceinline__ void attn_unit(const bf16* __restrict__ Qb, int ldq,
                                          const bf16* __restrict__ KA, const bf16* __restrict__ VA, const bf16* __restrict__ KRA, int nA,
                                          const bf16* __restrict__ KB, const bf16* __restrict__ VB, const bf16* __restrict__ KRB, int nB,
                                          int ldk, int qpos0, int kposB0, float sink_l2, bf16* __restrict__ Ob, char* lds) {
    constexpr int ND = 8;
    constexpr float C = Cst<DQK>::C;
    const int tid = threadIdx.x, wid = tid >> 6, lane = tid & 63, r32 = lane & 31, hi = lane >> 5;
    char* V_lds = lds + OFF_V; char* K_lds = lds + OFF_K; char* KR_lds = lds + OFF_KR;
    float* wsf = (float*)(lds + OFF_WS) + wid * 64; float* li_l = wsf; float* al_l = wsf + 32;
    float m_reg = -1e30f, l_reg = 0.f; f32x16 o[4] = {}; bf16x8 qr[ND];
    const bf16* Qw = Qb + (size_t)(wid * QBLK + r32) * ldq + hi * 8;
#pragma unroll
    for (int d0 = 0; d0 < ND; ++d0) qr[d0] = *reinterpret_cast<const bf16x8*>(Qw + d0 * 16);
    char* QR_lds = lds + OFF_QR;
    if constexpr (DQK == 192) {
#pragma unroll
        for (int dd = 0; dd < 4; ++dd) { const bf16x8 qv = *reinterpret_cast<const bf16x8*>(Qw + 128 + dd * 16); *(bf16x8*)(QR_lds + wid * 4096 + KRSWZ(r32, dd * 2 + hi)) = qv; }
    }
    const int sr = tid >> 4, sc = (tid & 15) * 8, vst0 = v_st(sr, sc), vst1 = v_st(32 + sr, sc);
    const int krr = tid >> 3, krc = tid & 7;
    const int vb0 = (int)(uintptr_t)(LAS char*)V_lds + v_rd_base(lane);
    const int NT = nA + nB;
    bf16x8 sv0, sv1, sk0, sk1, skr;
    const unsigned go0 = (unsigned)(sr * ldk + sc) * 2u, go1 = (unsigned)((32 + sr) * ldk + sc) * 2u, gor = (unsigned)(krr * 64 + krc * 8) * 2u;
#define SLOAD(t) do { const bool inA_ = (t) < nA; const int tt_ = inA_ ? (t) : (t) - nA; const char* Kt_ = (const char*)((inA_ ? KA : KB) + (size_t)tt_ * 64 * ldk); const char* Vt_ = (const char*)((inA_ ? VA : VB) + (size_t)tt_ * 64 * ldk); \
    sv0 = *reinterpret_cast<const bf16x8*>(Vt_ + go0); sv1 = *reinterpret_cast<const bf16x8*>(Vt_ + go1); \
    sk0 = *reinterpret_cast<const bf16x8*>(Kt_ + go0); sk1 = *reinterpret_cast<const bf16x8*>(Kt_ + go1); \
    if constexpr (DQK == 192) { const char* Rt_ = (const char*)((inA_ ? KRA : KRB) + (size_t)tt_ * 64 * 64); skr = *reinterpret_cast<const bf16x8*>(Rt_ + gor); } } while (0)
#define SWRITE(b) do { *(bf16x8*)(V_lds + (b) * SHM_V + vst0) = sv0; *(bf16x8*)(V_lds + (b) * SHM_V + vst1) = sv1; const int kc_ = sc * 2; \
    *(bf16x8*)(K_lds + (b) * SHM_K + KSWZ(sr, kc_)) = sk0; *(bf16x8*)(K_lds + (b) * SHM_K + KSWZ(32 + sr, kc_)) = sk1; \
    if constexpr (DQK == 192) { *(bf16x8*)(KR_lds + (b) * SHM_KR + KRSWZ(krr, krc)) = skr; } } while (0)
    SLOAD(0); VM_WAIT(); SWRITE(0); __syncthreads();
    for (int t = 0; t < NT; ++t) {
        const int cur = t & 1;
        if (t + 1 < NT) SLOAD(t + 1);
        f32x16 p0 = {}, p1 = {};
        { const char* Ks = K_lds + cur * SHM_K;
#pragma unroll
          for (int dg = 0; dg < 2; ++dg) {
            bf16x8 kf0[4], kf1[4];
#pragma unroll
            for (int dd = 0; dd < 4; ++dd) { const int cb = ((dg * 4 + dd) * 16 + hi * 8) * 2;
              kf0[dd] = *reinterpret_cast<const bf16x8*>(Ks + KSWZ(r32, cb)); kf1[dd] = *reinterpret_cast<const bf16x8*>(Ks + KSWZ(32 + r32, cb)); }
#pragma unroll
            for (int dd = 0; dd < 4; ++dd) {
              p0 = __builtin_amdgcn_mfma_f32_32x32x16_bf16(kf0[dd], qr[dg * 4 + dd], p0, 0, 0, 0);
              p1 = __builtin_amdgcn_mfma_f32_32x32x16_bf16(kf1[dd], qr[dg * 4 + dd], p1, 0, 0, 0); }
            SBAR();
          }
          if constexpr (DQK == 192) { const char* Rs = KR_lds + cur * SHM_KR; const char* Qs = QR_lds + wid * 4096;
            bf16x8 kf0[4], kf1[4], qf[4];
#pragma unroll
            for (int dd = 0; dd < 4; ++dd) { const int ch = dd * 2 + hi;
              kf0[dd] = *reinterpret_cast<const bf16x8*>(Rs + KRSWZ(r32, ch)); kf1[dd] = *reinterpret_cast<const bf16x8*>(Rs + KRSWZ(32 + r32, ch)); qf[dd] = *reinterpret_cast<const bf16x8*>(Qs + KRSWZ(r32, ch)); }
#pragma unroll
            for (int dd = 0; dd < 4; ++dd) {
              p0 = __builtin_amdgcn_mfma_f32_32x32x16_bf16(kf0[dd], qf[dd], p0, 0, 0, 0);
              p1 = __builtin_amdgcn_mfma_f32_32x32x16_bf16(kf1[dd], qf[dd], p1, 0, 0, 0); }
            SBAR();
          }
        }
        if constexpr (MASKED) { if (t >= nA) { const int qp = qpos0 + wid * QBLK + r32, kb = kposB0 + (t - nA) * 64;
#pragma unroll
            for (int r = 0; r < 16; ++r) { const int d = qp - (kb + crow(r, hi)); if (d > 128 || d < -128) p0[r] = -1e30f; const int d2 = d - 32; if (d2 > 128 || d2 < -128) p1[r] = -1e30f; } } }
        float mn, alpha; bf16x8 pa0, pa1, pa2, pa3;
        partialSM<DQK>(p0, p1, m_reg, mn, alpha);
        if (__any(alpha < 1.f)) { if (hi == 0) al_l[r32] = alpha; LDS_WAIT();
#pragma unroll
            for (int r = 0; r < 16; ++r) { const float al = al_l[crow(r, hi)];
#pragma unroll
                for (int d = 0; d < 4; ++d) o[d][r] *= al; } }
        finishSM(p0, p1, alpha, l_reg, pa0, pa1, pa2, pa3); SBAR();
        { const int vb = vb0 + cur * SHM_V;
          pv_one<0>(o[0], vb, pa0, pa1, pa2, pa3); pv_one<1>(o[1], vb, pa0, pa1, pa2, pa3); pv_one<2>(o[2], vb, pa0, pa1, pa2, pa3); pv_one<3>(o[3], vb, pa0, pa1, pa2, pa3); }
        if (t + 1 < NT) { VM_WAIT(); SWRITE(cur ^ 1); }
        __syncthreads();
    }
    l_reg += __builtin_amdgcn_exp2f(sink_l2 - m_reg * C);
    if (hi == 0) li_l[r32] = l_reg; LDS_WAIT();
    int obase = (wid * QBLK + 4 * hi) * 2048 + r32; asm volatile("" : "+v"(obase));
#pragma unroll
    for (int r = 0; r < 16; ++r) { const float rl = __builtin_amdgcn_rcpf(li_l[crow(r, hi)]); const int ro = ((r & 3) + 8 * (r >> 2)) * 2048;
#pragma unroll
        for (int d0 = 0; d0 < 4; ++d0) *(bf16*)((char*)Ob + (unsigned)(obase + ro + d0 * 32) * 2u) = (bf16)f2bf(o[d0][r] * rl); }
    LDS_WAIT();
#undef SLOAD
#undef SWRITE
}
}

__device__ __forceinline__ void attn_win_phase(Frame& F, int j) {
    const bf16* Q = WSP(bf16, WS_WQ); const bf16* K = WSP(bf16, WS_WK); const bf16* V = WSP(bf16, WS_WV); bf16* O = WSP(bf16, WS_AO);
    const bf16* CK = WSP(bf16, WS_CTXK) + (size_t)j * 2 * 512 * 512; const bf16* CV = WSP(bf16, WS_CTXV) + (size_t)j * 2 * 512 * 512;
    for (int un = F.bx; un < 1024; un += F.G) {
        const int h = un & 15, kvh = h >> 2; const float sink = F.in[I_SINK][j * 16 + h] * 1.4426950408889634f;
        if (un < 512) {
            const int qb = un >> 4, bs = qb >> 4, t0 = (qb & 15) * 256, row0 = MP + qb * 256;
            int kt0 = (t0 >> 6) - 2, kt1 = (t0 >> 6) + 5; if (kt0 < 0) kt0 = 0; if (kt1 > 63) kt1 = 63;
            const size_t kb = (size_t)(MP + bs * 4096 + kt0 * 64) * 512 + kvh * 128;
            att::attn_unit<128, true>(Q + (size_t)row0 * 2048 + h * 128, 2048, CK + (size_t)bs * 512 * 512 + kvh * 128, CV + (size_t)bs * 512 * 512 + kvh * 128, nullptr, 8,
                                     K + kb, V + kb, nullptr, kt1 - kt0 + 1, 512, t0, kt0 * 64, sink, O + (size_t)row0 * 2048 + h * 128, (char*)F.ldsg);
        } else {
            const int b = (un - 512) >> 4, row0 = b * 256; const size_t kb = (size_t)row0 * 512 + kvh * 128;
            att::attn_unit<128, false>(Q + (size_t)row0 * 2048 + h * 128, 2048, nullptr, nullptr, nullptr, 0,
                                      K + kb, V + kb, nullptr, 4, 512, 0, 0, sink, O + (size_t)row0 * 2048 + h * 128, (char*)F.ldsg);
        }
    }
}
__device__ __forceinline__ void attn_mla_phase(Frame& F) {
    const bf16* Q = WSP(bf16, WS_MQ); const bf16* KN = WSP(bf16, WS_MKN); const bf16* V = WSP(bf16, WS_MV); const bf16* KR = WSP(bf16, WS_MKR); bf16* O = WSP(bf16, WS_AO);
    for (int un = F.bx; un < 1024; un += F.G) {
        const int h = un & 15;
        if (un < 512) {
            const int qb = un >> 4, bs = qb >> 4, row0 = MP + qb * 256;
            const size_t ra = (size_t)bs * 512, rb = (size_t)1024 + MP + bs * 4096;
            att::attn_unit<192, false>(Q + (size_t)row0 * 3072 + h * 192, 3072, KN + ra * 2048 + h * 128, V + ra * 2048 + h * 128, KR + ra * 64, 8,
                                      KN + rb * 2048 + h * 128, V + rb * 2048 + h * 128, KR + rb * 64, 64, 2048, 0, 0, -1e30f, O + (size_t)row0 * 2048 + h * 128, (char*)F.ldsg);
        } else {
            const int b = (un - 512) >> 4, row0 = b * 256; const size_t rb = (size_t)1024 + row0;
            att::attn_unit<192, false>(Q + (size_t)row0 * 3072 + h * 192, 3072, nullptr, nullptr, nullptr, 0,
                                      KN + rb * 2048 + h * 128, V + rb * 2048 + h * 128, KR + rb * 64, 4, 2048, 0, 0, -1e30f, O + (size_t)row0 * 2048 + h * 128, (char*)F.ldsg);
        }
    }
}

__device__ __forceinline__ void mla_norm_phase(Frame& F) {
    const int gw = F.bx * NWAVES + F.wave, NGW = F.G * NWAVES, lane = F.lane;
    const float* D = WSP(float, WS_MD); bf16* CQ = WSP(bf16, WS_MCQ); bf16* CKV = WSP(bf16, WS_MCKV); bf16* KR = WSP(bf16, WS_MKR);
    const f32x2* tab = WSP(f32x2, WS_TABM);
    const float* qn = F.in[I_MQN]; const float* kvn = F.in[I_MKVN];
    for (int row = gw; row < MTOK; row += NGW) {
        const float* d = D + (size_t)row * 1024;
        {
            const f32x4 v0 = *(const f32x4*)(d + 4 * lane), v1 = *(const f32x4*)(d + 256 + 4 * lane);
            float ss = (v0[0] * v0[0] + v0[1] * v0[1]) + (v0[2] * v0[2] + v0[3] * v0[3]) + (v1[0] * v1[0] + v1[1] * v1[1]) + (v1[2] * v1[2] + v1[3] * v1[3]);
            const float rstd = rsqrtf(wave_sum(ss) * (1.f / 512.f) + EPS);
            const f32x4 y0 = v0 * rstd * *(const f32x4*)(qn + 4 * lane), y1 = v1 * rstd * *(const f32x4*)(qn + 256 + 4 * lane);
            v2u w; w.x = cvtpk(y0[0], y0[1]); w.y = cvtpk(y0[2], y0[3]); *(v2u*)(CQ + (size_t)row * 512 + 4 * lane) = w;
            w.x = cvtpk(y1[0], y1[1]); w.y = cvtpk(y1[2], y1[3]); *(v2u*)(CQ + (size_t)row * 512 + 256 + 4 * lane) = w;
        }
        {
            const f32x4 v0 = *(const f32x4*)(d + 512 + 4 * lane);
            float ss = (v0[0] * v0[0] + v0[1] * v0[1]) + (v0[2] * v0[2] + v0[3] * v0[3]);
            const float rstd = rsqrtf(wave_sum(ss) * (1.f / 256.f) + EPS);
            const f32x4 y0 = v0 * rstd * *(const f32x4*)(kvn + 4 * lane);
            v2u w; w.x = cvtpk(y0[0], y0[1]); w.y = cvtpk(y0[2], y0[3]); *(v2u*)(CKV + (size_t)(1024 + row) * 256 + 4 * lane) = w;
            if (row < MP) *(f32x4*)(F.out + O_CKV + (size_t)row * 256 + 4 * lane) = y0;
        }
        if (lane < 8) {
            const int ug = lane, idx0 = (ug & 3) * 4, d1 = (ug < 4 ? 0 : 32) + idx0;
            f32x4 a = *(const f32x4*)(d + 768 + 8 * ug), b = *(const f32x4*)(d + 768 + 8 * ug + 4);
            if (row < MP) { float* op = F.out + O_KR + (size_t)row * 64 + d1; *(f32x4*)op = a; *(f32x4*)(op + 16) = b; }
            else { const int t = row & 4095, pos = (ug < 4) ? (t >> 6) : (t & 63); const f32x4* tp = (const f32x4*)(tab + pos * 16 + idx0); const f32x4 cs0 = tp[0], cs1 = tp[1];
                const f32x4 co = {cs0[0], cs0[2], cs1[0], cs1[2]}, si = {cs0[1], cs0[3], cs1[1], cs1[3]};
                const f32x4 na = a * co - b * si, nb = b * co + a * si; a = na; b = nb; }
            *(v4u*)(KR + (size_t)(1024 + row) * 64 + 8 * ug) = pack8(a, b);
        }
    }
    const int gt = F.bx * 512 + F.tid, NGT = F.G * 512;
    for (int e = gt; e < 1024 * 256; e += NGT) CKV[e] = (bf16)f2bf(F.in[I_CCKV][e]);
    for (int e = gt; e < 1024 * 64; e += NGT) KR[e] = (bf16)f2bf(F.in[I_CKR][(e & ~63) + perm_mla(e & 63)]);
}

typedef short v4i16_t __attribute__((ext_vector_type(4)));
__device__ __forceinline__ s16x4 vtr(const LAS char* p) { return __builtin_bit_cast(s16x4, __builtin_amdgcn_ds_read_tr16_b64_v4i16((LAS v4i16_t*)p)); }
#define MFMA16(a, b, c) __builtin_amdgcn_mfma_f32_16x16x32_bf16((a), (b), (c), 0, 0, 0)
#define CAT8(L, H) (bf16x8){L[0], L[1], L[2], L[3], H[0], H[1], H[2], H[3]}

__device__ __forceinline__ void gla_prep_phase(Frame& F) {
    constexpr int PQ = 528, OQ = 0, OK_ = 64 * PQ, OKT = 2 * 64 * PQ, OUB = 3 * 64 * PQ, OHT = OUB + 4096, OAT = OHT + 2048;
    LAS char* L = (LAS char*)F.lds; const int tid = F.tid, lane = F.lane, wave = F.wave;
    const bf16* GQ = WSP(bf16, WS_GQ); const bf16* GK = WSP(bf16, WS_GK); const float* GU = WSP(float, WS_GU);
    for (int un = F.bx; un < 2048; un += F.G) {
        const int d = un & 1, ch = un >> 1, c = ch >> 2, h = ch & 3, row0 = c * 64;
        bf16* QT = WSP(bf16, WS_GQT) + (size_t)d * MTOK * 1024; bf16* KD = WSP(bf16, WS_GKD) + (size_t)d * MTOK * 1024;
        bf16* AM = WSP(bf16, WS_GAM) + ((size_t)d * 1024 + ch) * 4096; float* DEC = WSP(float, WS_GDEC) + ((size_t)d * 1024 + ch) * 256;
#pragma unroll
        for (int i = 0; i < 4; ++i) { const int e = tid + 512 * i, row = e >> 5, cc = e & 31; const size_t go = (size_t)(row0 + row) * 1024 + h * 256 + cc * 8;
            *(LAS v4u*)(L + OQ + row * PQ + cc * 16) = *(const v4u*)(GQ + go); *(LAS v4u*)(L + OK_ + row * PQ + cc * 16) = *(const v4u*)(GK + go); }
        if (tid < 256) { const int row = tid >> 2, q4 = tid & 3; *(LAS f32x4*)(L + OUB + (row * 16 + q4 * 4) * 4) = *(const f32x4*)(GU + (size_t)(row0 + row) * 32 + d * 16 + q4 * 4); }
        __syncthreads();
        {
            const int hf = tid >> 8, col = tid & 255;
            float w[16];
#pragma unroll
            for (int r = 0; r < 16; ++r) w[r] = F.in[I_GWA2][((size_t)d * 16 + r) * 1024 + h * 256 + col];
            const float bias = F.in[I_GBA][d * 1024 + h * 256 + col];
            float g[32]; float tot = 0.f;
#pragma unroll
            for (int ii = 0; ii < 32; ++ii) { const int i = hf * 32 + ii; float z = bias;
#pragma unroll
                for (int q4 = 0; q4 < 4; ++q4) { const f32x4 uv = *(const LAS f32x4*)(L + OUB + (i * 16 + q4 * 4) * 4); z += uv[0] * w[4 * q4] + uv[1] * w[4 * q4 + 1] + uv[2] * w[4 * q4 + 2] + uv[3] * w[4 * q4 + 3]; }
                const float ls = fminf(z, 0.f) - __logf(1.f + __expf(-fabsf(z)));
                g[ii] = ls * 0.0625f; tot += g[ii]; }
            ((LAS float*)(L + OHT))[hf * 256 + col] = tot;
            __syncthreads();
            const float other = ((const LAS float*)(L + OHT))[(1 - hf) * 256 + col];
            const float T = tot + other;
            float run = (d == 0) ? (hf == 1 ? other : 0.f) : (hf == 0 ? other : 0.f);
            if (hf == 0) DEC[col] = __expf(T);
#pragma unroll
            for (int s = 0; s < 32; ++s) {
                const int ii = (d == 0) ? s : 31 - s;
                run += (d == 0) ? g[s] : g[31 - s];
                const int i = hf * 32 + ii;
                LAS bf16* qp = (LAS bf16*)(L + OQ + i * PQ) + col; LAS bf16* kp = (LAS bf16*)(L + OK_ + i * PQ) + col; LAS bf16* ktp = (LAS bf16*)(L + OKT + i * PQ) + col;
                const float qv = bf2f(*qp), kv = bf2f(*kp);
                *qp = (bf16)f2bf(qv * __expf(run)); *ktp = (bf16)f2bf(kv * __expf(-run)); *kp = (bf16)f2bf(kv * __expf(T - run));
            }
        }
        __syncthreads();
        {
            const int gq = lane >> 4, cl = lane & 15;
#pragma unroll
            for (int s2 = 0; s2 < 2; ++s2) {
                const int T16 = 2 * wave + s2, ti = T16 >> 2, tj = T16 & 3;
                f32x4 acc = {0.f, 0.f, 0.f, 0.f};
#pragma unroll
                for (int ks = 0; ks < 8; ++ks) {
                    const bf16x8 a = *(const LAS bf16x8*)(L + OQ + (16 * ti + cl) * PQ + (32 * ks + 8 * gq) * 2);
                    const bf16x8 b = *(const LAS bf16x8*)(L + OKT + (16 * tj + cl) * PQ + (32 * ks + 8 * gq) * 2);
                    acc = MFMA16(a, b, acc);
                }
                const int jcol = 16 * tj + cl;
#pragma unroll
                for (int r = 0; r < 4; ++r) { const int i = 16 * ti + 4 * gq + r; const bool keep = (d == 0) ? (jcol <= i) : (jcol >= i);
                    ((LAS bf16*)(L + OAT))[i * 64 + jcol] = (bf16)f2bf(keep ? acc[r] : 0.f); }
            }
        }
        __syncthreads();
#pragma unroll
        for (int i = 0; i < 4; ++i) { const int e = tid + 512 * i, row = e >> 5, cc = e & 31; const size_t go = (size_t)(row0 + row) * 1024 + h * 256 + cc * 8;
            *(v4u*)(QT + go) = *(const LAS v4u*)(L + OQ + row * PQ + cc * 16); *(v4u*)(KD + go) = *(const LAS v4u*)(L + OK_ + row * PQ + cc * 16); }
        *(v4u*)(AM + tid * 8) = *(const LAS v4u*)(L + OAT + tid * 16);
        __syncthreads();
    }
}

__device__ __forceinline__ void gla_scan_item(Frame& F, int seq, int h, int d, int sl) {
    constexpr int PQ = 528, PK = 544, PA = 136, PV = 288;
    constexpr int OQ = 0, OK_ = 64 * PQ, OA = OK_ + 64 * PK, OV = OA + 64 * PA, ODEC = OV + 64 * PV;
    LAS char* L = (LAS char*)F.lds; const int tid = F.tid, lane = F.lane, wave = F.wave, gq = lane >> 4, cl = lane & 15;
    const bool sample = seq >= 32; const int base = sample ? MP + (seq - 32) * 4096 : seq * 256, nch = sample ? 64 : 4;
    const bf16* QT = WSP(bf16, WS_GQT) + (size_t)d * MTOK * 1024; const bf16* KD = WSP(bf16, WS_GKD) + (size_t)d * MTOK * 1024;
    const bf16* AM = WSP(bf16, WS_GAM) + (size_t)d * 1024 * 4096; const float* DEC = WSP(float, WS_GDEC) + (size_t)d * 1024 * 256;
    const bf16* GV = WSP(bf16, WS_GV); float* OD = WSP(float, d == 0 ? WS_GOF : WS_GOB);
    const int dvc = h * 512 + sl * 128;
    f32x4 S[16];
    if (sample) { const float* s0 = F.in[d == 0 ? I_SGF : I_SGB] + ((size_t)((seq - 32) * 4 + h) * 256) * 512 + sl * 128 + 16 * wave + cl;
#pragma unroll
        for (int t = 0; t < 16; ++t)
#pragma unroll
            for (int r = 0; r < 4; ++r) S[t][r] = s0[(size_t)(16 * t + 4 * gq + r) * 512];
    } else {
#pragma unroll
        for (int t = 0; t < 16; ++t) S[t] = (f32x4){0.f, 0.f, 0.f, 0.f};
    }
    v4u rq[4], rk[4], rv[2], ra; float rdec = 0.f;
#define GLOAD(ci) do { const int r0_ = base + 64 * (ci); const int chx_ = (r0_ >> 6) * 4 + h; \
    _Pragma("unroll") for (int i = 0; i < 4; ++i) { const int e = tid + 512 * i, row = e >> 5, cc = e & 31; const size_t go = (size_t)(r0_ + row) * 1024 + h * 256 + cc * 8; rq[i] = *(const v4u*)(QT + go); rk[i] = *(const v4u*)(KD + go); } \
    _Pragma("unroll") for (int i = 0; i < 2; ++i) { const int e = tid + 512 * i, row = e >> 4, cc = e & 15; rv[i] = *(const v4u*)(GV + (size_t)(r0_ + row) * 2048 + dvc + cc * 8); } \
    ra = *(const v4u*)(AM + (size_t)chx_ * 4096 + tid * 8); if (tid < 256) rdec = DEC[(size_t)chx_ * 256 + tid]; } while (0)
#define LWRITE() do { \
    _Pragma("unroll") for (int i = 0; i < 4; ++i) { const int e = tid + 512 * i, row = e >> 5, cc = e & 31; *(LAS v4u*)(L + OQ + row * PQ + cc * 16) = rq[i]; *(LAS v4u*)(L + OK_ + row * PK + cc * 16) = rk[i]; } \
    _Pragma("unroll") for (int i = 0; i < 2; ++i) { const int e = tid + 512 * i, row = e >> 4, cc = e & 15; *(LAS v4u*)(L + OV + row * PV + cc * 16) = rv[i]; } \
    { const int row = tid >> 3, cc = tid & 7; *(LAS v2u*)(L + OA + row * PA + cc * 16) = (v2u){ra.x, ra.y}; *(LAS v2u*)(L + OA + row * PA + cc * 16 + 8) = (v2u){ra.z, ra.w}; } \
    if (tid < 256) ((LAS float*)(L + ODEC))[tid] = rdec; } while (0)
    GLOAD(d == 0 ? 0 : nch - 1);
    LWRITE();
    __syncthreads();
    for (int s = 0; s < nch; ++s) {
        const int ci = d == 0 ? s : nch - 1 - s, row0 = base + 64 * ci;
        if (s + 1 < nch) GLOAD(d == 0 ? s + 1 : nch - 2 - s);
        f32x4 o[4];
#pragma unroll
        for (int ti = 0; ti < 4; ++ti) o[ti] = (f32x4){0.f, 0.f, 0.f, 0.f};
#pragma unroll
        for (int ks = 0; ks < 8; ++ks) {
            v4u bw; bw.x = cvtpk(S[2 * ks][0], S[2 * ks][1]); bw.y = cvtpk(S[2 * ks][2], S[2 * ks][3]); bw.z = cvtpk(S[2 * ks + 1][0], S[2 * ks + 1][1]); bw.w = cvtpk(S[2 * ks + 1][2], S[2 * ks + 1][3]);
            const bf16x8 bfr = __builtin_bit_cast(bf16x8, bw);
#pragma unroll
            for (int ti = 0; ti < 4; ++ti) {
                const LAS char* ap = L + OQ + (16 * ti + cl) * PQ + (32 * ks + 4 * gq) * 2;
                const s16x4 lo = *(const LAS s16x4*)ap, hi = *(const LAS s16x4*)(ap + 32);
                o[ti] = MFMA16(CAT8(lo, hi), bfr, o[ti]);
            }
        }
        bf16x8 vb[2];
#pragma unroll
        for (int ks = 0; ks < 2; ++ks) { const LAS char* vp = L + OV + (32 * ks + 4 * gq + (cl >> 2)) * PV + 32 * wave + 8 * (cl & 3);
            const s16x4 lo = vtr(vp), hi = vtr(vp + 16 * PV); vb[ks] = CAT8(lo, hi); }
#pragma unroll
        for (int ks = 0; ks < 2; ++ks)
#pragma unroll
            for (int ti = 0; ti < 4; ++ti) {
                const LAS char* ap = L + OA + (16 * ti + cl) * PA + (32 * ks + 4 * gq) * 2;
                const s16x4 lo = *(const LAS s16x4*)ap, hi = *(const LAS s16x4*)(ap + 32);
                o[ti] = MFMA16(CAT8(lo, hi), vb[ks], o[ti]);
            }
#pragma unroll
        for (int ti = 0; ti < 4; ++ti)
#pragma unroll
            for (int r = 0; r < 4; ++r) OD[(size_t)(row0 + 16 * ti + 4 * gq + r) * 2048 + dvc + 16 * wave + cl] = o[ti][r];
#pragma unroll
        for (int t = 0; t < 16; ++t) {
            const f32x4 dc = *(const LAS f32x4*)(L + ODEC + (16 * t + 4 * gq) * 4);
            S[t] = S[t] * dc;
#pragma unroll
            for (int ks = 0; ks < 2; ++ks) { const LAS char* kp = L + OK_ + (32 * ks + 4 * gq + (cl >> 2)) * PK + 32 * t + 8 * (cl & 3);
                const s16x4 lo = vtr(kp), hi = vtr(kp + 16 * PK); S[t] = MFMA16(CAT8(lo, hi), vb[ks], S[t]); }
        }
        __syncthreads();
        if (s + 1 < nch) { LWRITE(); }
        __syncthreads();
    }
    if (!sample) { float* so = F.out + (d == 0 ? O_GF : O_GB) + ((size_t)(seq * 4 + h) * 256) * 512 + sl * 128 + 16 * wave + cl;
#pragma unroll
        for (int t = 0; t < 16; ++t)
#pragma unroll
            for (int r = 0; r < 4; ++r) so[(size_t)(16 * t + 4 * gq + r) * 512] = S[t][r];
    }
#undef GLOAD
#undef LWRITE
}
__device__ __forceinline__ void gla_scan_phase(Frame& F) {
    const int NS = 64;
    if (F.G > 2 * NS) {
        if (F.bx < NS) { const int c = F.bx; gla_scan_item(F, 32 + (c >> 5), (c >> 3) & 3, (c >> 2) & 1, c & 3); }
        else for (int it = F.bx - NS; it < 1024; it += F.G - NS) gla_scan_item(F, it >> 5, (it >> 3) & 3, (it >> 2) & 1, it & 3);
    } else {
        for (int it = F.bx; it < 1024 + NS; it += F.G) { if (it < NS) gla_scan_item(F, 32 + (it >> 5), (it >> 3) & 3, (it >> 2) & 1, it & 3); else { const int i2 = it - NS; gla_scan_item(F, i2 >> 5, (i2 >> 3) & 3, (i2 >> 2) & 1, i2 & 3); } }
    }
}
__device__ __forceinline__ void gla_post_phase(Frame& F) {
    const int gw = F.bx * NWAVES + F.wave, NGW = F.G * NWAVES, lane = F.lane;
    const float* OFp = WSP(float, WS_GOF); const float* OBp = WSP(float, WS_GOB); const bf16* GR = WSP(bf16, WS_GR); bf16* AO = WSP(bf16, WS_AO); const float* gn = F.in[I_GNORM];
    for (int row = gw; row < MTOK; row += NGW) {
#pragma unroll
        for (int hh = 0; hh < 4; ++hh) {
            const size_t o0 = (size_t)row * 2048 + hh * 512 + 4 * lane;
            const f32x4 v0 = *(const f32x4*)(OFp + o0) + *(const f32x4*)(OBp + o0), v1 = *(const f32x4*)(OFp + o0 + 256) + *(const f32x4*)(OBp + o0 + 256);
            float ss = (v0[0] * v0[0] + v0[1] * v0[1]) + (v0[2] * v0[2] + v0[3] * v0[3]) + (v1[0] * v1[0] + v1[1] * v1[1]) + (v1[2] * v1[2] + v1[3] * v1[3]);
            const float rstd = rsqrtf(wave_sum(ss) * (1.f / 512.f) + EPS);
            const v2u r0 = *(const v2u*)(GR + o0), r1 = *(const v2u*)(GR + o0 + 256);
            f32x4 ra = {bf2f((unsigned short)(r0.x & 0xffff)), bf2f((unsigned short)(r0.x >> 16)), bf2f((unsigned short)(r0.y & 0xffff)), bf2f((unsigned short)(r0.y >> 16))};
            f32x4 rb = {bf2f((unsigned short)(r1.x & 0xffff)), bf2f((unsigned short)(r1.x >> 16)), bf2f((unsigned short)(r1.y & 0xffff)), bf2f((unsigned short)(r1.y >> 16))};
#pragma unroll
            for (int i = 0; i < 4; ++i) { ra[i] = ra[i] / (1.f + __expf(-ra[i])); rb[i] = rb[i] / (1.f + __expf(-rb[i])); }
            const f32x4 y0 = v0 * rstd * *(const f32x4*)(gn + 4 * lane) * ra, y1 = v1 * rstd * *(const f32x4*)(gn + 256 + 4 * lane) * rb;
            v2u w; w.x = cvtpk(y0[0], y0[1]); w.y = cvtpk(y0[2], y0[3]); *(v2u*)(AO + o0) = w;
            w.x = cvtpk(y1[0], y1[1]); w.y = cvtpk(y1[2], y1[3]); *(v2u*)(AO + o0 + 256) = w;
        }
    }
}

#ifndef MK_N_LAUNCHES
#define MK_N_LAUNCHES 1
#ifndef PG8_ALIGN
#define PG8_ALIGN true
#endif
#ifndef PG8_SP2
#define PG8_SP2 true
#endif
#endif
constexpr int N_PHASES = 35;
__global__ void __launch_bounds__(NWAVES * 64, 2) mk_fwd(Args args) {
    extern __shared__ __attribute__((aligned(16))) unsigned char lds[];
    Frame F;
    F.lds = (LAS unsigned char*)lds; F.ldsg = lds;
    F.tid = threadIdx.x; F.lane = F.tid & 63; F.wave = __builtin_amdgcn_readfirstlane(F.tid >> 6);
    F.G = gridDim.x; F.bx = blockIdx.x;
    F.in = args.in; F.out = args.out; F.ws = args.ws;
    volatile LAS unsigned* MISC = (volatile LAS unsigned*)(F.lds + MISC_OFF);
    if (F.tid < 32) MISC[F.tid] = 0u;
    __syncthreads();
    const int lo = args.ph_lo, hi = args.ph_hi;
    const bool use_bar = (hi - lo) > 1;
    XcdBarrier bar; bar.bar = (unsigned*)(F.ws + WS_CTL) + CW_BAR + args.li * XCD_BAR_WORDS; bar.x = 0; bar.st = nullptr;
    if (use_bar) bar = xcd_barrier_post((unsigned*)(F.ws + WS_CTL) + CW_BAR + args.li * XCD_BAR_WORDS, MISC + 8);
#ifdef PH_ONLY
#define IN(k) ((k) == PH_ONLY && lo <= (k) && (k) < hi)
#else
#define IN(k) (lo <= (k) && (k) < hi)
#endif
#define SEAM(k) do { if (IN(k) && IN((k) + 1)) xcd_barrier(bar); } while (0)
    LAS unsigned char* ring = F.lds;

#ifndef PROBE_MASK
#define PROBE_MASK 0ull
#endif
    constexpr unsigned long long REP_MASK = PROBE_MASK;
#define PHASE(k, ...) if (IN(k)) { if (((REP_MASK >> (k)) & 1ull) != 0ull) { const bool dry_ = true; (void)dry_; __VA_ARGS__ xcd_barrier(bar); } { const bool dry_ = false; (void)dry_; __VA_ARGS__ } } SEAM(k);
#define GATE(L, q) (dry_ ? (const float*)(F.ws + WS_CTL + 524288) : WSP(float, WS_MOD) + (size_t)((L) * 3) * 12288 + (q) * 2048)
    PHASE(0, p0_prologue(F);)

#define GEMM_PHASE(EpiT, epi, Aptr, Bptr, M_, N_, K_) do { int kk_ = (K_); asm volatile("" : "+s"(kk_)); pg8::Gemm g{(const pg8::bf16_t*)(Aptr), (const pg8::bf16_t*)(Bptr), (M_), (N_), kk_}; pg8::StaticOrder S; S.init((M_), (N_), F.G, F.bx); \
        pg8::gemm_phase<EpiT, pg8::StaticOrder, PG8_ALIGN, PG8_SP2>(ring, g, S, epi); } while (0)

#define LAYER_TAIL(P, L, WOT) \
    PHASE((P), EpiResid E{F.in[I_XP], F.in[I_XS], WSP(float, WS_X), GATE((L), 2), (L) == 0 ? 1 : 0}; GEMM_PHASE(EpiResid, E, WSP(bf16, WS_AO), (WOT), MTOK, DM, DM);) \
    PHASE((P) + 1, mod_phase(F, (L), 1, 0);) \
    PHASE((P) + 2, EpiRelu2 E{WSP(bf16, WS_HID), FFH}; GEMM_PHASE(EpiRelu2, E, WSP(bf16, WS_H), WSP(bf16, WS_W1T) + (size_t)(L) * FFH * DM, MTOK, FFH, DM);) \
    PHASE((P) + 3, EpiResid E{F.in[I_XP], F.in[I_XS], WSP(float, WS_X), GATE((L), 5), 0}; GEMM_PHASE(EpiResid, E, WSP(bf16, WS_HID), WSP(bf16, WS_W2T) + (size_t)(L) * DM * FFH, MTOK, DM, FFH);)

#define WIN_LAYER(P, L, J) \
    PHASE((P), mod_phase(F, (L), 0, (L) == 0 ? 1 : 0);) \
    PHASE((P) + 1, EpiQkvWin E{WSP(bf16, WS_WQ), WSP(bf16, WS_WK), WSP(bf16, WS_WV), F.out + O_WK, F.out + O_WV, (J), WSP(f32x2, WS_TABW)}; \
        GEMM_PHASE(EpiQkvWin, E, WSP(bf16, WS_H), WSP(bf16, WS_WQKVT) + (size_t)(J) * 3072 * DM, MTOK, 3072, DM);) \
    PHASE((P) + 2, attn_win_phase(F, (J));) \
    LAYER_TAIL((P) + 3, (L), WSP(bf16, WS_WWOT) + (size_t)(J) * DM * DM)

    WIN_LAYER(1, 0, 0)
    PHASE(8, mod_phase(F, 1, 0, 0);)
    PHASE(9, EpiF32 E{WSP(float, WS_MD), 1024}; GEMM_PHASE(EpiF32, E, WSP(bf16, WS_H), WSP(bf16, WS_MWDT), MTOK, 1024, DM);)
    PHASE(10, mla_norm_phase(F);)
    PHASE(11, EpiMlaQ E{WSP(bf16, WS_MQ), WSP(f32x2, WS_TABM)}; GEMM_PHASE(EpiMlaQ, E, WSP(bf16, WS_MCQ), WSP(bf16, WS_MWUQT), MTOK, 3072, 512);)
    PHASE(12, EpiMlaKV E{WSP(bf16, WS_MKN), WSP(bf16, WS_MV)}; GEMM_PHASE(EpiMlaKV, E, WSP(bf16, WS_MCKV), WSP(bf16, WS_MWUKVT), MTOK + 1024, 4096, 256);)
    PHASE(13, attn_mla_phase(F);)
    LAYER_TAIL(14, 1, WSP(bf16, WS_MWOT))
    PHASE(18, mod_phase(F, 2, 0, 0);)
    PHASE(19, EpiGlaIn E{WSP(bf16, WS_GQ), WSP(bf16, WS_GK), WSP(bf16, WS_GV), WSP(bf16, WS_GR), WSP(float, WS_GU)}; GEMM_PHASE(EpiGlaIn, E, WSP(bf16, WS_H), WSP(bf16, WS_GWINT), MTOK, 6400, DM);)
    PHASE(20, gla_prep_phase(F);)
    PHASE(21, gla_scan_phase(F);)
    PHASE(22, gla_post_phase(F);)
    LAYER_TAIL(23, 2, WSP(bf16, WS_GWOT))
    WIN_LAYER(27, 3, 1)
    PHASE(34, final_phase(F);)
#undef IN
#undef SEAM
}

extern "C" void kernel_launch(void* const* d_in, const int* in_sizes, int n_in, void* d_out, int out_size, void* d_ws, size_t ws_size, hipStream_t stream) {
    static int grid = 0;
    if (grid == 0) {
        if (n_in != 31 || (size_t)out_size != O_END || ws_size < WS_END) { fprintf(stderr, "kernel_launch: shape mismatch n_in %d out %d ws %zu (need %zu)\n", n_in, out_size, ws_size, (size_t)WS_END); grid = -1; return; }
        int dev = 0, cus = 0, per_cu = 0;
        if (hipGetDevice(&dev) != hipSuccess || hipDeviceGetAttribute(&cus, hipDeviceAttributeMultiprocessorCount, dev) != hipSuccess) { grid = -1; return; }
        if (hipFuncSetAttribute((const void*)mk_fwd, hipFuncAttributeMaxDynamicSharedMemorySize, LDS_BYTES) != hipSuccess) { fprintf(stderr, "kernel_launch: hipFuncSetAttribute failed\n"); grid = -1; return; }
        if (hipOccupancyMaxActiveBlocksPerMultiprocessor(&per_cu, (const void*)mk_fwd, NWAVES * 64, LDS_BYTES) != hipSuccess || per_cu < 1) fprintf(stderr, "kernel_launch: occupancy query says %d\n", per_cu);
        (void)hipGetLastError();
        grid = cus;
    }
    if (grid < 0) return;
    if (hipMemsetAsync((char*)d_ws + WS_CTL, 0, CTL_ZERO_BYTES, stream) != hipSuccess) return;
    Args a{};
    for (int i = 0; i < 31; ++i) a.in[i] = (const float*)d_in[i];
    a.in[31] = nullptr;
    a.out = (float*)d_out; a.ws = (unsigned char*)d_ws; a.pad = 0; a.rep_mask = 0ull; a.rep_n = 1; a.pad2 = 0;
#if MK_N_LAUNCHES == 1
    a.ph_lo = 0; a.ph_hi = N_PHASES; a.li = 0;
    hipLaunchKernelGGL(mk_fwd, dim3(grid), dim3(NWAVES * 64), LDS_BYTES, stream, a);
#else
    for (int p = 0; p < N_PHASES; ++p) { a.ph_lo = p; a.ph_hi = p + 1; a.li = 0; hipLaunchKernelGGL(mk_fwd, dim3(grid), dim3(NWAVES * 64), LDS_BYTES, stream, a); }
#endif
}
```

Before: 7.269 ms.

## Fold adaLN RMSNorm and shift into GEMM epilogues, removing standalone mod phases

The separate modulate/RMSNorm phases before each projection GEMM are removed. The residual epilogue now writes the unnormalised, gain-scaled bf16 activation H plus per-row partial sums of squares. The consuming GEMM epilogue then applies the row rstd and adds a precomputed shift·W bias vector, which a new prologue phase computes for all eight sites. This removes seven grid-wide phases and barriers and one full read/write pass over the activations per sub-layer. In exchange it adds epilogue work and extra matvec work for the shift term, and it changes rounding because rstd is applied after the bf16 matmul.

```diff
diff --git a/kernel.hip b/kernel.hip
--- a/kernel.hip
+++ b/kernel.hip
@@ -247,9 +247,10 @@
 constexpr float EPS = 1e-6f;
 constexpr size_t MiB = 1u << 20;
 constexpr size_t WS_CTL = 0, CTL_ZERO_BYTES = 1 * MiB;
-constexpr size_t WS_MOD = 1 * MiB;
-constexpr size_t WS_TABW = 2 * MiB;
-constexpr size_t WS_TABM = 2 * MiB + 65536;
+constexpr size_t WS_MOD = 2 * MiB;
+constexpr size_t WS_TABW = 2 * MiB + 655360;
+constexpr size_t WS_TABM = 2 * MiB + 720896;
+constexpr size_t WS_SW = 3 * MiB;
 constexpr size_t WS_W1T = 4 * MiB;
 constexpr size_t WS_W2T = 132 * MiB;
 constexpr size_t WS_WQKVT = 260 * MiB;
@@ -271,7 +272,8 @@
 constexpr size_t WS_MD = WS_SCR, WS_MCQ = WS_SCR + 64 * MiB, WS_MCKV = WS_SCR + 80 * MiB, WS_MKR = WS_SCR + 89 * MiB, WS_MQ = WS_SCR + 92 * MiB, WS_MKN = WS_SCR + 188 * MiB, WS_MV = WS_SCR + 256 * MiB;
 constexpr size_t WS_GQ = WS_SCR, WS_GK = WS_SCR + 32 * MiB, WS_GV = WS_SCR + 64 * MiB, WS_GR = WS_SCR + 128 * MiB, WS_GU = WS_SCR + 192 * MiB,
                  WS_GQT = WS_SCR + 194 * MiB, WS_GKD = WS_SCR + 258 * MiB, WS_GAM = WS_SCR + 322 * MiB, WS_GDEC = WS_SCR + 338 * MiB, WS_GOF = WS_SCR + 340 * MiB, WS_GOB = WS_SCR + 468 * MiB;
-constexpr size_t WS_END = WS_SCR + 596 * MiB;
+constexpr size_t WS_PART = WS_SCR + 596 * MiB;
+constexpr size_t WS_END = WS_PART + 16 * MiB;
 constexpr size_t O_YP = 0, O_YS = 16777216, O_WK = 33554432, O_WV = 41943040, O_CKV = 50331648, O_KR = 52428800, O_GF = 52953088, O_GB = 69730304, O_END = 86507520;
 constexpr int CW_BAR = 4096;
 constexpr int RING_BYTES = 131072, MISC_OFF = 135168 + 320, LDS_BYTES = 147456;
@@ -284,93 +286,131 @@
 
 __device__ __forceinline__ int cond_of_pm(int pm) { return pm < 32 ? 0 : (pm >> 4) - 1; }
 
+__device__ __forceinline__ v4u pack8(const f32x4& a, const f32x4& b) { v4u w; w.x = cvtpk(a[0], a[1]); w.y = cvtpk(a[2], a[3]); w.z = cvtpk(b[0], b[1]); w.w = cvtpk(b[2], b[3]); return w; }
+
+struct NormIn {
+    const float* part; const float* sW; const LAS float* lrs; int pm0;
+    __device__ __forceinline__ float rstd(int row, int pm) const {
+        if (pm == pm0) return lrs[row & 255];
+        const f32x4* pp = (const f32x4*)(part + (size_t)row * 32); f32x4 t = pp[0];
+#pragma unroll
+        for (int i = 1; i < 8; ++i) t += pp[i];
+        return rsqrtf(((t[0] + t[1]) + (t[2] + t[3])) * (1.f / 2048.f) + EPS);
+    }
+    __device__ __forceinline__ const float* swp(int pm) const { return sW + (size_t)cond_of_pm(pm) * 8192; }
+};
+
 struct EpiResid {
     static constexpr bool PERM = true, AFTER_DRAIN = false;
     const float* xp; const float* xs; float* X; const float* gate; int first;
+    bf16* H; const float* ng; const float* nsc; float* rss;
+    __device__ __forceinline__ void operator()(const pg8::f32x4 (&acc)[2][2][4][2], const pg8::Unit& u, int wr, int wc, int fr, int fq) const {
+        const int row0 = u.pm * 256 + wr * 64 + fr, col0 = u.pn * 256 + wc * 32 + 8 * fq, cond = cond_of_pm(u.pm);
+        const float* gp = gate + (size_t)cond * 12288 + col0;
+        f32x4 gv[2][2], av[2][2];
+#pragma unroll
+        for (int bj = 0; bj < 2; ++bj)
+#pragma unroll
+            for (int n = 0; n < 2; ++n) { gv[bj][n] = *(const f32x4*)(gp + bj * 128 + 4 * n);
+                av[bj][n] = H ? *(const f32x4*)(ng + col0 + bj * 128 + 4 * n) * (*(const f32x4*)(nsc + (size_t)cond * 12288 + col0 + bj * 128 + 4 * n) + 1.f) : (f32x4){0.f, 0.f, 0.f, 0.f}; }
+        f32x4 xv[2][2][2];
+#define ER_LOAD(r, buf) do { const int row_ = row0 + ((r) >> 2) * 128 + ((r) & 3) * 16; const float* sp_ = first ? (row_ < MP ? xp + (size_t)row_ * DM : xs + (size_t)(row_ - MP) * DM) : X + (size_t)row_ * DM; \
+        _Pragma("unroll") for (int bj = 0; bj < 2; ++bj) { xv[buf][bj][0] = *(const f32x4*)(sp_ + col0 + bj * 128); xv[buf][bj][1] = *(const f32x4*)(sp_ + col0 + bj * 128 + 4); } } while (0)
+        ER_LOAD(0, 0);
+#pragma unroll
+        for (int r = 0; r < 8; ++r) {
+            if (r + 1 < 8) ER_LOAD(r + 1, (r + 1) & 1);
+            SBAR();
+            const int ai = r >> 2, m = r & 3, row = row0 + ai * 128 + m * 16;
+            float* dp = X + (size_t)row * DM;
+            float ss = 0.f;
+#pragma unroll
+            for (int bj = 0; bj < 2; ++bj) {
+                const int c = col0 + bj * 128;
+                const f32x4 x0 = xv[r & 1][bj][0] + gv[bj][0] * acc[ai][bj][m][0], x1 = xv[r & 1][bj][1] + gv[bj][1] * acc[ai][bj][m][1];
+                *(f32x4*)(dp + c) = x0; *(f32x4*)(dp + c + 4) = x1;
+                if (H) { ss += (x0[0] * x0[0] + x0[1] * x0[1]) + (x0[2] * x0[2] + x0[3] * x0[3]) + (x1[0] * x1[0] + x1[1] * x1[1]) + (x1[2] * x1[2] + x1[3] * x1[3]);
+                    *(v4u*)(H + (size_t)row * DM + c) = pack8(x0 * av[bj][0], x1 * av[bj][1]); }
+            }
+            if (H) { ss += __shfl_xor(ss, 16); ss += __shfl_xor(ss, 32);
+                if (fq == 0) rss[(size_t)row * 32 + u.pn * 4 + wc] = ss; }
+            SBAR();
+        }
+#undef ER_LOAD
+    }
+};
+
+struct EpiRelu2 {
+    static constexpr bool PERM = true, AFTER_DRAIN = false;
+    bf16* O; int ldc; NormIn ni;
     __device__ __forceinline__ void operator()(const pg8::f32x4 (&acc)[2][2][4][2], const pg8::Unit& u, int wr, int wc, int fr, int fq) const {
         const int row0 = u.pm * 256 + wr * 64 + fr, col0 = u.pn * 256 + wc * 32 + 8 * fq;
-        const float* gp = gate + (size_t)cond_of_pm(u.pm) * 12288 + col0;
-        f32x4 gv[2][2];
+        const float* swp = ni.swp(u.pm) + col0; f32x4 sw[2][2];
 #pragma unroll
         for (int bj = 0; bj < 2; ++bj)
 #pragma unroll
-            for (int n = 0; n < 2; ++n) gv[bj][n] = *(const f32x4*)(gp + bj * 128 + 4 * n);
+            for (int n = 0; n < 2; ++n) sw[bj][n] = *(const f32x4*)(swp + bj * 128 + 4 * n);
 #pragma unroll
         for (int ai = 0; ai < 2; ++ai)
 #pragma unroll
             for (int m = 0; m < 4; ++m) {
-                const int row = row0 + ai * 128 + m * 16;
-                const float* sp = first ? (row < MP ? xp + (size_t)row * DM : xs + (size_t)(row - MP) * DM) : X + (size_t)row * DM;
-                float* dp = X + (size_t)row * DM;
-#pragma unroll
-                for (int bj = 0; bj < 2; ++bj)
-#pragma unroll
-                    for (int n = 0; n < 2; ++n) {
-                        const int c = col0 + bj * 128 + 4 * n;
-                        const f32x4 xv = *(const f32x4*)(sp + c);
-                        *(f32x4*)(dp + c) = xv + gv[bj][n] * acc[ai][bj][m][n];
-                    }
+                const int row = row0 + ai * 128 + m * 16; const float rs = ni.rstd(row, u.pm);
+                bf16* rp = O + (size_t)row * ldc + col0;
+#pragma unroll
+                for (int bj = 0; bj < 2; ++bj) {
+                    f32x4 a = acc[ai][bj][m][0] * rs + sw[bj][0], b = acc[ai][bj][m][1] * rs + sw[bj][1];
+                    a = __builtin_elementwise_max(a, (f32x4){0.f, 0.f, 0.f, 0.f}); b = __builtin_elementwise_max(b, (f32x4){0.f, 0.f, 0.f, 0.f});
+                    a = a * a; b = b * b;
+                    *(v4u*)(rp + bj * 128) = pack8(a, b);
+                }
             }
     }
 };
 
-struct EpiRelu2 {
+struct EpiF32 {
     static constexpr bool PERM = true, AFTER_DRAIN = false;
-    bf16* O; int ldc;
+    float* O; int ldc; NormIn ni;
     __device__ __forceinline__ void operator()(const pg8::f32x4 (&acc)[2][2][4][2], const pg8::Unit& u, int wr, int wc, int fr, int fq) const {
         const int row0 = u.pm * 256 + wr * 64 + fr, col0 = u.pn * 256 + wc * 32 + 8 * fq;
+        const float* swp = ni.swp(u.pm) + col0; f32x4 sw[2][2];
+#pragma unroll
+        for (int bj = 0; bj < 2; ++bj)
+#pragma unroll
+            for (int n = 0; n < 2; ++n) sw[bj][n] = *(const f32x4*)(swp + bj * 128 + 4 * n);
 #pragma unroll
         for (int ai = 0; ai < 2; ++ai)
 #pragma unroll
             for (int m = 0; m < 4; ++m) {
-                bf16* rp = O + (size_t)(row0 + ai * 128 + m * 16) * ldc + col0;
-#pragma unroll
-                for (int bj = 0; bj < 2; ++bj) {
-                    f32x4 a = acc[ai][bj][m][0], b = acc[ai][bj][m][1];
-                    a = __builtin_elementwise_max(a, (f32x4){0.f, 0.f, 0.f, 0.f}); b = __builtin_elementwise_max(b, (f32x4){0.f, 0.f, 0.f, 0.f});
-                    a = a * a; b = b * b;
-                    v4u w; w.x = cvtpk(a[0], a[1]); w.y = cvtpk(a[2], a[3]); w.z = cvtpk(b[0], b[1]); w.w = cvtpk(b[2], b[3]);
-                    *(v4u*)(rp + bj * 128) = w;
-                }
+                const int row = row0 + ai * 128 + m * 16; const float rs = ni.rstd(row, u.pm);
+                float* rp = O + (size_t)row * ldc + col0;
+#pragma unroll
+                for (int bj = 0; bj < 2; ++bj) { *(f32x4*)(rp + bj * 128) = acc[ai][bj][m][0] * rs + sw[bj][0]; *(f32x4*)(rp + bj * 128 + 4) = acc[ai][bj][m][1] * rs + sw[bj][1]; }
             }
     }
 };
-
-struct EpiF32 {
-    static constexpr bool PERM = true, AFTER_DRAIN = false;
-    float* O; int ldc;
-    __device__ __forceinline__ void operator()(const pg8::f32x4 (&acc)[2][2][4][2], const pg8::Unit& u, int wr, int wc, int fr, int fq) const {
-        const int row0 = u.pm * 256 + wr * 64 + fr, col0 = u.pn * 256 + wc * 32 + 8 * fq;
-#pragma unroll
-        for (int ai = 0; ai < 2; ++ai)
-#pragma unroll
-            for (int m = 0; m < 4; ++m) {
-                float* rp = O + (size_t)(row0 + ai * 128 + m * 16) * ldc + col0;
-#pragma unroll
-                for (int bj = 0; bj < 2; ++bj) { *(f32x4*)(rp + bj * 128) = acc[ai][bj][m][0]; *(f32x4*)(rp + bj * 128 + 4) = acc[ai][bj][m][1]; }
-            }
-    }
-};
-
-__device__ __forceinline__ v4u pack8(const f32x4& a, const f32x4& b) { v4u w; w.x = cvtpk(a[0], a[1]); w.y = cvtpk(a[2], a[3]); w.z = cvtpk(b[0], b[1]); w.w = cvtpk(b[2], b[3]); return w; }
 
 struct EpiQkvWin {
     static constexpr bool PERM = true, AFTER_DRAIN = false;
-    bf16 *Q, *K, *V; float* outk; float* outv; int j; const f32x2* tab;
+    bf16 *Q, *K, *V; float* outk; float* outv; int j; const f32x2* tab; NormIn ni;
     __device__ __forceinline__ void operator()(const pg8::f32x4 (&acc)[2][2][4][2], const pg8::Unit& u, int wr, int wc, int fr, int fq) const {
         const int row0 = u.pm * 256 + wr * 64 + fr, cl = wc * 32 + 8 * fq;
         const int pn = u.pn; const bool sample = u.pm >= 32;
         const int ug = 4 * wc + fq, idx0 = (ug & 7) * 4, d1 = (ug < 8 ? 0 : 64) + idx0;
+        const float* swp = ni.swp(u.pm) + u.pn * 256 + cl; f32x4 sw[2][2];
+#pragma unroll
+        for (int bj = 0; bj < 2; ++bj)
+#pragma unroll
+            for (int n = 0; n < 2; ++n) sw[bj][n] = *(const f32x4*)(swp + bj * 128 + 4 * n);
 #pragma unroll
         for (int ai = 0; ai < 2; ++ai)
 #pragma unroll
             for (int m = 0; m < 4; ++m) {
-                const int row = row0 + ai * 128 + m * 16;
+                const int row = row0 + ai * 128 + m * 16; const float rs = ni.rstd(row, u.pm);
                 f32x4 cs0 = {1.f, 0.f, 1.f, 0.f}, cs1 = {1.f, 0.f, 1.f, 0.f};
                 if (sample && pn < 10) { const int t = row & 4095, pos = (ug < 8) ? (t >> 6) : (t & 63); const f32x4* tp = (const f32x4*)(tab + pos * 32 + idx0); cs0 = tp[0]; cs1 = tp[1]; }
 #pragma unroll
                 for (int bj = 0; bj < 2; ++bj) {
-                    f32x4 a = acc[ai][bj][m][0], b = acc[ai][bj][m][1];
+                    f32x4 a = acc[ai][bj][m][0] * rs + sw[bj][0], b = acc[ai][bj][m][1] * rs + sw[bj][1];
                     if (pn < 10) {
                         if (sample) {
                             const f32x4 co = {cs0[0], cs0[2], cs1[0], cs1[2]}, si = {cs0[1], cs0[3], cs1[1], cs1[3]};
@@ -437,17 +477,22 @@
 
 struct EpiGlaIn {
     static constexpr bool PERM = true, AFTER_DRAIN = false;
-    bf16 *q, *k, *v, *r; float* uo;
+    bf16 *q, *k, *v, *r; float* uo; NormIn ni;
     __device__ __forceinline__ void operator()(const pg8::f32x4 (&acc)[2][2][4][2], const pg8::Unit& u, int wr, int wc, int fr, int fq) const {
         const int row0 = u.pm * 256 + wr * 64 + fr, cl = wc * 32 + 8 * fq; const int pn = u.pn;
+        const float* swp = ni.swp(u.pm) + pn * 256 + cl; f32x4 sw[2][2];
+#pragma unroll
+        for (int bj = 0; bj < 2; ++bj)
+#pragma unroll
+            for (int n = 0; n < 2; ++n) sw[bj][n] = *(const f32x4*)(swp + bj * 128 + 4 * n);
 #pragma unroll
         for (int ai = 0; ai < 2; ++ai)
 #pragma unroll
             for (int m = 0; m < 4; ++m) {
-                const int row = row0 + ai * 128 + m * 16;
+                const int row = row0 + ai * 128 + m * 16; const float rs = ni.rstd(row, u.pm);
 #pragma unroll
                 for (int bj = 0; bj < 2; ++bj) {
-                    f32x4 a = acc[ai][bj][m][0], b = acc[ai][bj][m][1];
+                    f32x4 a = acc[ai][bj][m][0] * rs + sw[bj][0], b = acc[ai][bj][m][1] * rs + sw[bj][1];
                     const int c = pn * 256 + bj * 128 + cl;
                     if (pn < 4) { a = a * 0.0625f; b = b * 0.0625f; *(v4u*)(q + (size_t)row * 1024 + c) = pack8(a, b); }
                     else if (pn < 8) { *(v4u*)(k + (size_t)row * 1024 + (c - 1024)) = pack8(a, b); }
@@ -465,6 +510,17 @@
     const float* const* in; float* out; unsigned char* ws;
 };
 #define WSP(T, off) ((T*)(F.ws + (off)))
+constexpr int LDS_RSTD_OFF = 131072;
+__device__ __forceinline__ int prep_rstd(Frame& F, const pg8::StaticOrder& S, int site) {
+    pg8::Unit u0; int pm0 = -1; if (S.next(0, u0)) pm0 = u0.pm;
+    LAS float* lrs = (LAS float*)(F.lds + LDS_RSTD_OFF);
+    if (pm0 >= 0 && F.tid < 256) { const int row = pm0 * 256 + F.tid; const f32x4* pp = (const f32x4*)(WSP(float, WS_PART) + ((size_t)site * MTOK + row) * 32); f32x4 t = pp[0];
+#pragma unroll
+        for (int i = 1; i < 8; ++i) t += pp[i];
+        lrs[F.tid] = rsqrtf(((t[0] + t[1]) + (t[2] + t[3])) * (1.f / 2048.f) + EPS); }
+    __syncthreads();
+    return pm0;
+}
 
 __device__ __forceinline__ int perm_win(int p) { const int u = p >> 3, v = p & 7; return (u < 8 ? 0 : 64) + (u & 7) * 4 + (v & 3) + ((v & 4) ? 32 : 0); }
 __device__ __forceinline__ int perm_mla(int p) { const int u = p >> 3, v = p & 7; return (u < 4 ? 0 : 32) + (u & 3) * 4 + (v & 3) + ((v & 4) ? 16 : 0); }
@@ -557,24 +613,57 @@
 __device__ __forceinline__ const float* x_row(Frame& F, int L, int row) {
     return L == 0 ? (row < MP ? F.in[I_XP] + (size_t)row * DM : F.in[I_XS] + (size_t)(row - MP) * DM) : WSP(float, WS_X) + (size_t)row * DM;
 }
-__device__ __forceinline__ void mod_phase(Frame& F, int L, int which, int first) {
+__device__ __forceinline__ void p1_phase(Frame& F) {
     const int gw = F.bx * NWAVES + F.wave, NGW = F.G * NWAVES, lane = F.lane;
     for (int rb = gw; rb < MTOK / 8; rb += NGW) {
         const int row0 = rb * 8, cond = row0 < MP ? 0 : (row0 >> 12) - 1;
-        const float* mv = WSP(float, WS_MOD) + (size_t)(L * 3 + cond) * 12288 + (which ? 3 * 2048 : 0);
-        const float* g = F.in[I_NORMG] + (size_t)(L * 2 + which) * 2048;
-        f32x4 a[8], s[8];
-#pragma unroll
-        for (int jj = 0; jj < 8; ++jj) { const int col = 4 * lane + 256 * jj; const f32x4 gv = *(const f32x4*)(g + col), sc = *(const f32x4*)(mv + 2048 + col); s[jj] = *(const f32x4*)(mv + col); a[jj] = gv * (sc + 1.f); }
+        const float* mv = WSP(float, WS_MOD) + (size_t)cond * 12288;
+        const float* g = F.in[I_NORMG];
+        f32x4 a[8];
+#pragma unroll
+        for (int jj = 0; jj < 8; ++jj) { const int col = 4 * lane + 256 * jj; a[jj] = *(const f32x4*)(g + col) * (*(const f32x4*)(mv + 2048 + col) + 1.f); }
         for (int r = 0; r < 8; ++r) {
-            const int row = row0 + r; const float* xr = x_row(F, first ? 0 : 1, row);
+            const int row = row0 + r; const float* xr = x_row(F, 0, row);
             f32x4 v[8]; float ss = 0.f;
 #pragma unroll
             for (int jj = 0; jj < 8; ++jj) { v[jj] = *(const f32x4*)(xr + 4 * lane + 256 * jj); ss += (v[jj][0] * v[jj][0] + v[jj][1] * v[jj][1]) + (v[jj][2] * v[jj][2] + v[jj][3] * v[jj][3]); }
-            const float rstd = rsqrtf(wave_sum(ss) * (1.f / 2048.f) + EPS);
+            ss = wave_sum(ss);
+            if (lane < 32) WSP(float, WS_PART)[(size_t)row * 32 + lane] = lane == 0 ? ss : 0.f;
             bf16* hr = WSP(bf16, WS_H) + (size_t)row * DM;
 #pragma unroll
-            for (int jj = 0; jj < 8; ++jj) { const f32x4 y = v[jj] * rstd * a[jj] + s[jj]; v2u w; w.x = cvtpk(y[0], y[1]); w.y = cvtpk(y[2], y[3]); *(v2u*)(hr + 4 * lane + 256 * jj) = w; }
+            for (int jj = 0; jj < 8; ++jj) { const f32x4 y = v[jj] * a[jj]; v2u w; w.x = cvtpk(y[0], y[1]); w.y = cvtpk(y[2], y[3]); *(v2u*)(hr + 4 * lane + 256 * jj) = w; }
+        }
+    }
+    constexpr int NCH = 96 + 256 + 32 + 256 + 200 + 256 + 96 + 256;
+    for (int ch = gw; ch < NCH; ch += NGW) {
+        int c = ch, site = 0; const bf16* Wt = WSP(bf16, WS_WQKVT);
+        if (c >= 96) { c -= 96; site = 1; Wt = WSP(bf16, WS_W1T);
+          if (c >= 256) { c -= 256; site = 2; Wt = WSP(bf16, WS_MWDT);
+            if (c >= 32) { c -= 32; site = 3; Wt = WSP(bf16, WS_W1T) + (size_t)1 * FFH * DM;
+              if (c >= 256) { c -= 256; site = 4; Wt = WSP(bf16, WS_GWINT);
+                if (c >= 200) { c -= 200; site = 5; Wt = WSP(bf16, WS_W1T) + (size_t)2 * FFH * DM;
+                  if (c >= 256) { c -= 256; site = 6; Wt = WSP(bf16, WS_WQKVT) + (size_t)3072 * DM;
+                    if (c >= 96) { c -= 96; site = 7; Wt = WSP(bf16, WS_W1T) + (size_t)3 * FFH * DM; } } } } } } }
+        const int L = site >> 1, which = site & 1;
+        const float* sv = WSP(float, WS_MOD) + (size_t)(L * 3) * 12288 + (which ? 3 * 2048 : 0);
+        f32x4 s0[3][4], s1[3][4];
+#pragma unroll
+        for (int cc = 0; cc < 3; ++cc)
+#pragma unroll
+            for (int jj = 0; jj < 4; ++jj) { const float* sp = sv + (size_t)cc * 12288 + 8 * lane + 512 * jj; s0[cc][jj] = *(const f32x4*)sp; s1[cc][jj] = *(const f32x4*)(sp + 4); }
+        float* so = WSP(float, WS_SW) + (size_t)site * 3 * 8192;
+        for (int r = 0; r < 32; ++r) {
+            const int n = c * 32 + r; const bf16* wr_ = Wt + (size_t)n * DM + 8 * lane;
+            float d0 = 0.f, d1 = 0.f, d2 = 0.f;
+#pragma unroll
+            for (int jj = 0; jj < 4; ++jj) { const v4u w = *(const v4u*)(wr_ + 512 * jj);
+                const f32x4 wa = {__builtin_bit_cast(float, w.x << 16), __builtin_bit_cast(float, w.x & 0xffff0000u), __builtin_bit_cast(float, w.y << 16), __builtin_bit_cast(float, w.y & 0xffff0000u)};
+                const f32x4 wb = {__builtin_bit_cast(float, w.z << 16), __builtin_bit_cast(float, w.z & 0xffff0000u), __builtin_bit_cast(float, w.w << 16), __builtin_bit_cast(float, w.w & 0xffff0000u)};
+                f32x4 t = wa * s0[0][jj] + wb * s1[0][jj]; d0 += (t[0] + t[1]) + (t[2] + t[3]);
+                t = wa * s0[1][jj] + wb * s1[1][jj]; d1 += (t[0] + t[1]) + (t[2] + t[3]);
+                t = wa * s0[2][jj] + wb * s1[2][jj]; d2 += (t[0] + t[1]) + (t[2] + t[3]); }
+            d0 = wave_sum(d0); d1 = wave_sum(d1); d2 = wave_sum(d2);
+            if (lane == 0) { so[n] = d0; so[8192 + n] = d1; so[2 * 8192 + n] = d2; }
         }
     }
 }
@@ -1020,7 +1109,7 @@
 #define PG8_SP2 true
 #endif
 #endif
-constexpr int N_PHASES = 35;
+constexpr int N_PHASES = 28;
 __global__ void __launch_bounds__(NWAVES * 64, 2) mk_fwd(Args args) {
     extern __shared__ __attribute__((aligned(16))) unsigned char lds[];
     Frame F;
@@ -1049,40 +1138,43 @@
     constexpr unsigned long long REP_MASK = PROBE_MASK;
 #define PHASE(k, ...) if (IN(k)) { if (((REP_MASK >> (k)) & 1ull) != 0ull) { const bool dry_ = true; (void)dry_; __VA_ARGS__ xcd_barrier(bar); } { const bool dry_ = false; (void)dry_; __VA_ARGS__ } } SEAM(k);
 #define GATE(L, q) (dry_ ? (const float*)(F.ws + WS_CTL + 524288) : WSP(float, WS_MOD) + (size_t)((L) * 3) * 12288 + (q) * 2048)
+#define NORMIN(site) NormIn{WSP(float, WS_PART) + (size_t)(site) * MTOK * 32, WSP(float, WS_SW) + (size_t)(site) * 3 * 8192, (const LAS float*)(F.lds + LDS_RSTD_OFF), pm0_}
     PHASE(0, p0_prologue(F);)
+    PHASE(1, p1_phase(F);)
 
 #define GEMM_PHASE(EpiT, epi, Aptr, Bptr, M_, N_, K_) do { int kk_ = (K_); asm volatile("" : "+s"(kk_)); pg8::Gemm g{(const pg8::bf16_t*)(Aptr), (const pg8::bf16_t*)(Bptr), (M_), (N_), kk_}; pg8::StaticOrder S; S.init((M_), (N_), F.G, F.bx); \
         pg8::gemm_phase<EpiT, pg8::StaticOrder, PG8_ALIGN, PG8_SP2>(ring, g, S, epi); } while (0)
 
+#define GEMM_PHASE_N(site, EpiT, EPI_INIT, Aptr, Bptr, M_, N_, K_) do { int kk_ = (K_); asm volatile("" : "+s"(kk_)); pg8::Gemm g{(const pg8::bf16_t*)(Aptr), (const pg8::bf16_t*)(Bptr), (M_), (N_), kk_}; pg8::StaticOrder S; S.init((M_), (N_), F.G, F.bx); \
+        const int pm0_ = prep_rstd(F, S, (site)); EpiT E EPI_INIT; pg8::gemm_phase<EpiT, pg8::StaticOrder, PG8_ALIGN, PG8_SP2>(ring, g, S, E); } while (0)
+#define ARGS(...) {__VA_ARGS__}
 #define LAYER_TAIL(P, L, WOT) \
-    PHASE((P), EpiResid E{F.in[I_XP], F.in[I_XS], WSP(float, WS_X), GATE((L), 2), (L) == 0 ? 1 : 0}; GEMM_PHASE(EpiResid, E, WSP(bf16, WS_AO), (WOT), MTOK, DM, DM);) \
-    PHASE((P) + 1, mod_phase(F, (L), 1, 0);) \
-    PHASE((P) + 2, EpiRelu2 E{WSP(bf16, WS_HID), FFH}; GEMM_PHASE(EpiRelu2, E, WSP(bf16, WS_H), WSP(bf16, WS_W1T) + (size_t)(L) * FFH * DM, MTOK, FFH, DM);) \
-    PHASE((P) + 3, EpiResid E{F.in[I_XP], F.in[I_XS], WSP(float, WS_X), GATE((L), 5), 0}; GEMM_PHASE(EpiResid, E, WSP(bf16, WS_HID), WSP(bf16, WS_W2T) + (size_t)(L) * DM * FFH, MTOK, DM, FFH);)
+    PHASE((P), EpiResid E{F.in[I_XP], F.in[I_XS], WSP(float, WS_X), GATE((L), 2), (L) == 0 ? 1 : 0, dry_ ? (bf16*)nullptr : WSP(bf16, WS_H), F.in[I_NORMG] + (size_t)((L) * 2 + 1) * 2048, \
+            WSP(float, WS_MOD) + (size_t)((L) * 3) * 12288 + 4 * 2048, WSP(float, WS_PART) + (size_t)(2 * (L) + 1) * MTOK * 32}; GEMM_PHASE(EpiResid, E, WSP(bf16, WS_AO), (WOT), MTOK, DM, DM);) \
+    PHASE((P) + 1, GEMM_PHASE_N(2 * (L) + 1, EpiRelu2, ARGS(WSP(bf16, WS_HID), FFH, NORMIN(2 * (L) + 1)), WSP(bf16, WS_H), WSP(bf16, WS_W1T) + (size_t)(L) * FFH * DM, MTOK, FFH, DM);) \
+    PHASE((P) + 2, EpiResid E{F.in[I_XP], F.in[I_XS], WSP(float, WS_X), GATE((L), 5), 0, (dry_ || (L) == 3) ? (bf16*)nullptr : WSP(bf16, WS_H), F.in[I_NORMG] + (size_t)(((L) + 1) * 2) * 2048, \
+            WSP(float, WS_MOD) + (size_t)(((L) + 1) * 3) * 12288 + 1 * 2048, WSP(float, WS_PART) + (size_t)(2 * ((L) + 1)) * MTOK * 32}; GEMM_PHASE(EpiResid, E, WSP(bf16, WS_HID), WSP(bf16, WS_W2T) + (size_t)(L) * DM * FFH, MTOK, DM, FFH);)
 
 #define WIN_LAYER(P, L, J) \
-    PHASE((P), mod_phase(F, (L), 0, (L) == 0 ? 1 : 0);) \
-    PHASE((P) + 1, EpiQkvWin E{WSP(bf16, WS_WQ), WSP(bf16, WS_WK), WSP(bf16, WS_WV), F.out + O_WK, F.out + O_WV, (J), WSP(f32x2, WS_TABW)}; \
-        GEMM_PHASE(EpiQkvWin, E, WSP(bf16, WS_H), WSP(bf16, WS_WQKVT) + (size_t)(J) * 3072 * DM, MTOK, 3072, DM);) \
-    PHASE((P) + 2, attn_win_phase(F, (J));) \
-    LAYER_TAIL((P) + 3, (L), WSP(bf16, WS_WWOT) + (size_t)(J) * DM * DM)
-
-    WIN_LAYER(1, 0, 0)
-    PHASE(8, mod_phase(F, 1, 0, 0);)
-    PHASE(9, EpiF32 E{WSP(float, WS_MD), 1024}; GEMM_PHASE(EpiF32, E, WSP(bf16, WS_H), WSP(bf16, WS_MWDT), MTOK, 1024, DM);)
-    PHASE(10, mla_norm_phase(F);)
-    PHASE(11, EpiMlaQ E{WSP(bf16, WS_MQ), WSP(f32x2, WS_TABM)}; GEMM_PHASE(EpiMlaQ, E, WSP(bf16, WS_MCQ), WSP(bf16, WS_MWUQT), MTOK, 3072, 512);)
-    PHASE(12, EpiMlaKV E{WSP(bf16, WS_MKN), WSP(bf16, WS_MV)}; GEMM_PHASE(EpiMlaKV, E, WSP(bf16, WS_MCKV), WSP(bf16, WS_MWUKVT), MTOK + 1024, 4096, 256);)
-    PHASE(13, attn_mla_phase(F);)
-    LAYER_TAIL(14, 1, WSP(bf16, WS_MWOT))
-    PHASE(18, mod_phase(F, 2, 0, 0);)
-    PHASE(19, EpiGlaIn E{WSP(bf16, WS_GQ), WSP(bf16, WS_GK), WSP(bf16, WS_GV), WSP(bf16, WS_GR), WSP(float, WS_GU)}; GEMM_PHASE(EpiGlaIn, E, WSP(bf16, WS_H), WSP(bf16, WS_GWINT), MTOK, 6400, DM);)
-    PHASE(20, gla_prep_phase(F);)
-    PHASE(21, gla_scan_phase(F);)
-    PHASE(22, gla_post_phase(F);)
-    LAYER_TAIL(23, 2, WSP(bf16, WS_GWOT))
-    WIN_LAYER(27, 3, 1)
-    PHASE(34, final_phase(F);)
+    PHASE((P), GEMM_PHASE_N(2 * (L), EpiQkvWin, ARGS(WSP(bf16, WS_WQ), WSP(bf16, WS_WK), WSP(bf16, WS_WV), F.out + O_WK, F.out + O_WV, (J), WSP(f32x2, WS_TABW), NORMIN(2 * (L))), \
+        WSP(bf16, WS_H), WSP(bf16, WS_WQKVT) + (size_t)(J) * 3072 * DM, MTOK, 3072, DM);) \
+    PHASE((P) + 1, attn_win_phase(F, (J));) \
+    LAYER_TAIL((P) + 2, (L), WSP(bf16, WS_WWOT) + (size_t)(J) * DM * DM)
+
+    WIN_LAYER(2, 0, 0)
+    PHASE(7, GEMM_PHASE_N(2, EpiF32, ARGS(WSP(float, WS_MD), 1024, NORMIN(2)), WSP(bf16, WS_H), WSP(bf16, WS_MWDT), MTOK, 1024, DM);)
+    PHASE(8, mla_norm_phase(F);)
+    PHASE(9, EpiMlaQ E{WSP(bf16, WS_MQ), WSP(f32x2, WS_TABM)}; GEMM_PHASE(EpiMlaQ, E, WSP(bf16, WS_MCQ), WSP(bf16, WS_MWUQT), MTOK, 3072, 512);)
+    PHASE(10, EpiMlaKV E{WSP(bf16, WS_MKN), WSP(bf16, WS_MV)}; GEMM_PHASE(EpiMlaKV, E, WSP(bf16, WS_MCKV), WSP(bf16, WS_MWUKVT), MTOK + 1024, 4096, 256);)
+    PHASE(11, attn_mla_phase(F);)
+    LAYER_TAIL(12, 1, WSP(bf16, WS_MWOT))
+    PHASE(15, GEMM_PHASE_N(4, EpiGlaIn, ARGS(WSP(bf16, WS_GQ), WSP(bf16, WS_GK), WSP(bf16, WS_GV), WSP(bf16, WS_GR), WSP(float, WS_GU), NORMIN(4)), WSP(bf16, WS_H), WSP(bf16, WS_GWINT), MTOK, 6400, DM);)
+    PHASE(16, gla_prep_phase(F);)
+    PHASE(17, gla_scan_phase(F);)
+    PHASE(18, gla_post_phase(F);)
+    LAYER_TAIL(19, 2, WSP(bf16, WS_GWOT))
+    WIN_LAYER(22, 3, 1)
+    PHASE(27, final_phase(F);)
 #undef IN
 #undef SEAM
 }
```

Result: no change. 7.181 ms (-1.2%).
